# Optimization experiments

Measured on AMD Instinct MI355X. Metric: run time of the kernel, lower is better.

## Reference

```python
"""One inference step of a hybrid flow-matching backbone (Hymba-style parallel head groups:
bidirectional RWKV-7 time mixing + chunked gMLP spatial gating, SwiGLU channel mixer, adaLN
modulation, context as an un-noised prefix sharing the trunk weights).

Inputs:
  x_prompt    (BATCH, SEQ, D_MODEL)          context tokens of new requests (group i)
  x_sample    (DEC_BATCH, DEC_SEQ, D_MODEL)  noisy latent tokens on a GRID_W-wide grid (group ii)
  state_rwkv  (DEC_BATCH, DEPTH, 2, N_HEADS_A, HEAD_A, HEAD_A) cached final context-scan states
              of group (ii) (axis 2: 0 = forward scan, 1 = backward scan; matrix S[v, k])
  c           (DEC_BATCH, D_MODEL)           conditioning vector of the latent requests
  c_ctx       (D_MODEL,)                     learned conditioning vector for context tokens
  + per-layer weights stacked on a leading DEPTH axis.
Outputs (tuple):
  y_prompt        (BATCH, SEQ, D_MODEL)          context stream after the last layer + final RMSNorm
  y_sample        (DEC_BATCH, DEC_SEQ, D_MODEL)  latent stream after the last layer + final RMSNorm
  new_state_rwkv  (BATCH, DEPTH, 2, N_HEADS_A, HEAD_A, HEAD_A) final context-scan states per layer
"""
import jax, jax.numpy as jnp
from jax import lax

D_MODEL = 2048
BATCH = 16
SEQ = 256
DEPTH = 4
DEC_BATCH = 4
DEC_SEQ = 4096

GRID_W = 64
D_MIX = D_MODEL
D_A = D_MIX // 2
HEAD_A = 64
N_HEADS_A = D_A // HEAD_A
D_B = D_MIX - D_A
N_GROUPS_B = 8
HEAD_B = D_B // N_GROUPS_B
CHUNK = 128
DECAY_LORA = 64
A_LORA = 64
GATE_LORA = 160
C_SHIFT = 3 * D_A + DECAY_LORA + A_LORA + GATE_LORA
P_IN = C_SHIFT + 2 * D_B
D_FF = -(-8 * D_MODEL // (3 * 256)) * 256
RMS_EPS = 1e-6
GN_EPS = HEAD_A * 1e-5
LN_EPS = 1e-5
F32 = jnp.float32


def _rmsnorm(x, g):
    xf = x.astype(F32)
    y = xf * lax.rsqrt(jnp.mean(xf * xf, axis=-1, keepdims=True) + RMS_EPS)
    return (y * g).astype(x.dtype)


def _shift_context(p, mu):
    prev = jnp.pad(p[:, :-1], ((0, 0), (1, 0), (0, 0)))
    nxt = jnp.pad(p[:, 1:], ((0, 0), (0, 1), (0, 0)))
    return p + mu[0] * (prev - p) + mu[1] * (nxt - p)


def _shift_grid(p, mu):
    B, T, C = p.shape
    rows = T // GRID_W
    g = p.reshape(B, rows, GRID_W, C)
    left = jnp.pad(g[:, :, :-1], ((0, 0), (0, 0), (1, 0), (0, 0)))
    right = jnp.pad(g[:, :, 1:], ((0, 0), (0, 0), (0, 1), (0, 0)))
    up = jnp.pad(g[:, :-1], ((0, 0), (1, 0), (0, 0), (0, 0)))
    down = jnp.pad(g[:, 1:], ((0, 0), (0, 1), (0, 0), (0, 0)))
    out = g + mu[0] * (left - g) + mu[1] * (right - g) + mu[2] * (up - g) + mu[3] * (down - g)
    return out.reshape(B, T, C)


def _delta_scan(r, w, k, v, aa, bb, s0, reverse):
    xs = tuple(jnp.moveaxis(t, 1, 0) for t in (r, w, k, v, aa, bb))

    def step(S, inp):
        r_t, w_t, k_t, v_t, a_t, b_t = inp
        sa = jnp.einsum('bhvk,bhk->bhv', S, a_t)
        S = S * w_t[:, :, None, :] + sa[..., None] * b_t[:, :, None, :] + v_t[..., None] * k_t[:, :, None, :]
        return S, jnp.einsum('bhvk,bhk->bhv', S, r_t)

    s_fin, ys = lax.scan(step, s0, xs, reverse=reverse)
    return jnp.moveaxis(ys, 0, 1), s_fin


def _group_norm(y, w, b):
    mean = jnp.mean(y, axis=-1, keepdims=True)
    yc = y - mean
    var = jnp.mean(yc * yc, axis=-1, keepdims=True)
    return yc * lax.rsqrt(var + GN_EPS) * w + b


def _rwkv7_bidir(p, s0, lp):
    dtype = p.dtype
    p = p.astype(F32)
    B, T, _ = p.shape
    r, k, v, wd, ad, gd = jnp.split(
        p, [D_A, 2 * D_A, 3 * D_A, 3 * D_A + DECAY_LORA, 3 * D_A + DECAY_LORA + A_LORA], axis=-1)
    heads = lambda t: t.reshape(B, T, N_HEADS_A, HEAD_A)
    kk = heads(k * lp['k_k'])
    kk = kk * lax.rsqrt(jnp.maximum(jnp.sum(kk * kk, axis=-1, keepdims=True), 1e-24))
    gate = jax.nn.sigmoid(gd) @ lp['g2']
    rh, vh = heads(r), heads(v)
    wt = jnp.tanh(wd)
    out = jnp.zeros((B, T, N_HEADS_A, HEAD_A), F32)
    finals = []
    for d in range(2):
        w_log = -jax.nn.softplus(-(lp['w0'][d] + wt @ lp['w2'][d])) - 0.5
        decay = heads(jnp.exp(-jnp.exp(w_log)))
        a = jax.nn.sigmoid(lp['a0'][d] + ad @ lp['a2'][d])
        kd = heads(k * (1.0 + (a - 1.0) * lp['k_a']))
        y, s_fin = _delta_scan(rh, decay, kd, vh, -kk, kk * heads(a),
                               s0[:, d].astype(F32), reverse=(d == 1))
        out = out + _group_norm(y, lp['gn_w'], lp['gn_b']) \
            + jnp.sum(rh * kd * lp['r_k'], axis=-1, keepdims=True) * vh
        finals.append(s_fin)
    o = (out.reshape(B, T, D_A) * gate).astype(dtype)
    return o, jnp.stack(finals, axis=1)


def _chunk_gmlp(p, lp):
    dtype = p.dtype
    B, T, _ = p.shape
    u, v = jnp.split(p, 2, axis=-1)
    v = v.astype(F32).reshape(B, T // CHUNK, CHUNK, N_GROUPS_B, HEAD_B)
    mean = jnp.mean(v, axis=-1, keepdims=True)
    vc = v - mean
    v = vc * lax.rsqrt(jnp.mean(vc * vc, axis=-1, keepdims=True) + LN_EPS) * lp['gmlp_ln_g'] + lp['gmlp_ln_b']
    s = jnp.einsum('gij,bnjgd->bnigd', lp['w_spatial'], v) + lp['b_spatial'].T[:, :, None]
    return (u * s.reshape(B, T, D_B)).astype(dtype)


def _layer(x, mod, s0, shift_fn, lp):
    sh1, sc1, g1, sh2, sc2, g2 = jnp.split(mod, 6, axis=-1)
    h = _rmsnorm(x, lp['norm1_g']) * (1.0 + sc1) + sh1
    p = h @ lp['w_in']
    o_a, s_fin = _rwkv7_bidir(shift_fn(p[..., :C_SHIFT], lp['mu_shift']), s0, lp)
    o_b = _chunk_gmlp(jax.nn.gelu(p[..., C_SHIFT:]), lp)
    x = x + g1 * (jnp.concatenate([o_a, o_b], axis=-1) @ lp['w_out'])
    h = _rmsnorm(x, lp['norm2_g']) * (1.0 + sc2) + sh2
    ff = (jax.nn.silu(h @ lp['w_ffn_gate']) * (h @ lp['w_ffn_up'])) @ lp['w_ffn_down']
    return x + g2 * ff, s_fin


def setup_inputs(seed: int = 0) -> dict:
    key = jax.random.key(seed)
    ks = jax.random.split(key, 32)
    nrm = lambda k, shape, s: jax.random.normal(k, shape, F32) * s
    L = DEPTH
    return {
        'x_prompt': nrm(ks[0], (BATCH, SEQ, D_MODEL), 1.0),
        'x_sample': nrm(ks[1], (DEC_BATCH, DEC_SEQ, D_MODEL), 1.0),
        'state_rwkv': nrm(ks[2], (DEC_BATCH, DEPTH, 2, N_HEADS_A, HEAD_A, HEAD_A), 1.0),
        'c': nrm(ks[3], (DEC_BATCH, D_MODEL), 1.0),
        'c_ctx': nrm(ks[4], (D_MODEL,), 1.0),
        'w_mod': nrm(ks[5], (L, D_MODEL, 6 * D_MODEL), 0.5 * D_MODEL ** -0.5),
        'b_mod': nrm(ks[6], (L, 6 * D_MODEL), 0.02),
        'norm1_g': 1.0 + nrm(ks[7], (L, D_MODEL), 0.05),
        'w_in': nrm(ks[8], (L, D_MODEL, P_IN), D_MODEL ** -0.5),
        'mu_shift': jax.random.uniform(ks[9], (L, 4, C_SHIFT), F32, 0.0, 0.5),
        'w0': jax.random.uniform(ks[10], (L, 2, D_A), F32, -4.0, 1.0),
        'w2': nrm(ks[11], (L, 2, DECAY_LORA, D_A), 0.5 * DECAY_LORA ** -0.5),
        'a0': nrm(ks[12], (L, 2, D_A), 0.5),
        'a2': nrm(ks[13], (L, 2, A_LORA, D_A), 0.5 * A_LORA ** -0.5),
        'g2': nrm(ks[14], (L, GATE_LORA, D_A), GATE_LORA ** -0.5),
        'k_k': 0.85 + nrm(ks[15], (L, D_A), 0.05),
        'k_a': 1.0 + nrm(ks[16], (L, D_A), 0.05),
        'r_k': nrm(ks[17], (L, N_HEADS_A, HEAD_A), 0.1),
        'gn_w': 1.0 + nrm(ks[18], (L, N_HEADS_A, HEAD_A), 0.05),
        'gn_b': nrm(ks[19], (L, N_HEADS_A, HEAD_A), 0.02),
        'gmlp_ln_g': 1.0 + nrm(ks[20], (L, N_GROUPS_B, HEAD_B), 0.05),
        'gmlp_ln_b': nrm(ks[21], (L, N_GROUPS_B, HEAD_B), 0.02),
        'w_spatial': nrm(ks[22], (L, N_GROUPS_B, CHUNK, CHUNK), CHUNK ** -0.5),
        'b_spatial': 1.0 + nrm(ks[23], (L, N_GROUPS_B, CHUNK), 0.05),
        'w_out': nrm(ks[24], (L, D_MIX, D_MODEL), D_MIX ** -0.5),
        'norm2_g': 1.0 + nrm(ks[25], (L, D_MODEL), 0.05),
        'w_ffn_gate': nrm(ks[26], (L, D_MODEL, D_FF), D_MODEL ** -0.5),
        'w_ffn_up': nrm(ks[27], (L, D_MODEL, D_FF), D_MODEL ** -0.5),
        'w_ffn_down': nrm(ks[28], (L, D_FF, D_MODEL), D_FF ** -0.5),
        'final_norm_g': 1.0 + nrm(ks[29], (D_MODEL,), 0.05),
    }


def reference(x_prompt, x_sample, state_rwkv, c, c_ctx, w_mod, b_mod, norm1_g, w_in, mu_shift,
              w0, w2, a0, a2, g2, k_k, k_a, r_k, gn_w, gn_b, gmlp_ln_g, gmlp_ln_b, w_spatial,
              b_spatial, w_out, norm2_g, w_ffn_gate, w_ffn_up, w_ffn_down, final_norm_g):
    x_ctx = x_prompt
    x_lat = x_sample
    s0_ctx = jnp.zeros((x_prompt.shape[0], 2, N_HEADS_A, HEAD_A, HEAD_A), F32)
    ctx_states = []
    for l in range(DEPTH):
        lp = {
            'norm1_g': norm1_g[l], 'w_in': w_in[l], 'mu_shift': mu_shift[l],
            'w0': w0[l], 'w2': w2[l], 'a0': a0[l], 'a2': a2[l], 'g2': g2[l],
            'k_k': k_k[l], 'k_a': k_a[l], 'r_k': r_k[l], 'gn_w': gn_w[l], 'gn_b': gn_b[l],
            'gmlp_ln_g': gmlp_ln_g[l], 'gmlp_ln_b': gmlp_ln_b[l],
            'w_spatial': w_spatial[l], 'b_spatial': b_spatial[l], 'w_out': w_out[l],
            'norm2_g': norm2_g[l], 'w_ffn_gate': w_ffn_gate[l], 'w_ffn_up': w_ffn_up[l],
            'w_ffn_down': w_ffn_down[l],
        }
        mod_ctx = (jax.nn.silu(c_ctx) @ w_mod[l] + b_mod[l])[None, None, :]
        mod_lat = (jax.nn.silu(c) @ w_mod[l] + b_mod[l])[:, None, :]
        x_ctx, s_ctx = _layer(x_ctx, mod_ctx, s0_ctx, _shift_context, lp)
        ctx_states.append(s_ctx)
        x_lat, _ = _layer(x_lat, mod_lat, state_rwkv[:, l], _shift_grid, lp)
    new_state_rwkv = jnp.stack(ctx_states, axis=1).astype(x_prompt.dtype)
    y_prompt = _rmsnorm(x_ctx, final_norm_g)
    y_sample = _rmsnorm(x_lat, final_norm_g)
    return (y_prompt, y_sample, new_state_rwkv)
```

## Files before the change

### kernel.hip

```cpp
#include <hip/hip_runtime.h>
#include <cstdio>
#include <cstdint>

#ifndef PROBE_DUP
#define PROBE_DUP -1
#endif
#ifndef PROBE_SUB
#define PROBE_SUB 0
#endif
#ifndef MK_N_LAUNCHES
#define MK_N_LAUNCHES 1
#endif

namespace pg8 {
#define PG8_LAS __attribute__((address_space(3)))
typedef unsigned short bf16_t;
typedef short bf16x8 __attribute__((ext_vector_type(8)));
typedef float f32x4 __attribute__((ext_vector_type(4)));
typedef unsigned u32x4 __attribute__((ext_vector_type(4)));
constexpr int BM = 256, BK = 64, HALF = 128, HTB = HALF * BK * 2  , STAGE_BYTES = 8 * HTB, NXCD = 8, WGM = 8;

__host__ __device__ __forceinline__ int lds_byte(int r, int c) { const int st = (r >> 4) * 2 + (c >> 5), rr = r & 15, cc = c & 31, ob = rr * 64 + cc * 2; return st * 1024 + (ob ^ (((ob >> 9) & 1) << 5)); }
__host__ __device__ __forceinline__ void stage_rc(int b, int& R, int& C) { const int st = b / 1024, sb = b % 1024, swz = sb ^ (((sb >> 9) & 1) << 5); R = (st >> 1) * 16 + swz / 64; C = (st & 1) * 32 + (swz % 64) / 2; }
__host__ __device__ __forceinline__ int perm32(int rho) { const int n = rho >> 4, i = rho & 15; return 8 * (i >> 2) + 4 * n + (i & 3); }

struct Unit { int pm, pn, k0, nk, bh; };
struct Gemm { const bf16_t* A; const bf16_t* Bt; int M, N, K; };

struct StaticOrder {
    int nM, nN, nwg, G, c, nkt, full, rem;
    __host__ __device__ void init(int M, int N, int G_, int c_, int K_) { nM = M / BM; nN = N / BM; nwg = nM * nN; G = G_; c = c_; nkt = K_ / BK; full = nwg / G; rem = nwg - full * G; }
    __host__ __device__ bool next(int i, Unit& u) const {
        const long L = (long)i * G + c; if (L >= nwg) return false;
        int wgid = (int)L; { const int q = nwg / NXCD, r = nwg % NXCD, xcd = wgid % NXCD, off = wgid / NXCD; wgid = (xcd < r ? xcd * (q + 1) : r * (q + 1) + (xcd - r) * q) + off; }
        const int nig = WGM * nN, gid = wgid / nig, fm = gid * WGM, gsz = (nM - fm) < WGM ? (nM - fm) : WGM;
        u.pm = fm + ((wgid % nig) % gsz); u.pn = (wgid % nig) / gsz; u.k0 = 0; u.nk = nkt; u.bh = -1;
#if defined(__HIP_DEVICE_COMPILE__)
        u.pm = __builtin_amdgcn_readfirstlane(u.pm); u.pn = __builtin_amdgcn_readfirstlane(u.pn);
#endif
        return true;
    }
    __device__ __forceinline__ void a_ready(const Unit&) const {}
    __device__ __forceinline__ void done(const Unit&) const {}
};
struct FullRoundsOrder : StaticOrder {
    __host__ __device__ bool split() const { return rem > 0 && 2 * rem <= G; }
    __host__ __device__ bool next(int i, Unit& u) const { if (split() && i >= full) return false; return StaticOrder::next(i, u); }
};
struct TailHalfOrder : StaticOrder {
    __host__ __device__ bool next(int i, Unit& u) const {
        if (!(rem > 0 && 2 * rem <= G) || i > 0 || c >= 2 * rem) return false;
        StaticOrder t = *this; t.c = c >> 1; if (!t.StaticOrder::next(full, u)) return false;
        u.bh = c & 1; return true;
    }
};

__device__ __forceinline__ unsigned cvt_pk_bf16(float lo, float hi) { unsigned r; asm volatile("v_cvt_pk_bf16_f32 %0, %1, %2" : "=v"(r) : "v"(lo), "v"(hi)); return r; }

template <class Epi, class Sched, bool ALIGN_EPI = false, bool SP2 = false, bool HALFB = false>
__device__ __forceinline__ void gemm_phase(PG8_LAS unsigned char* lds, const Gemm g, const Sched& S, const Epi& E, int wid) {
    asm volatile("" : "+s"(wid)); int lane; asm volatile("v_mbcnt_lo_u32_b32 %0, -1, 0\n\tv_mbcnt_hi_u32_b32 %0, -1, %0" : "=v"(lane));
    const int tid = wid * 64 + lane, wr = wid >> 2, wc = wid & 3, fr = lane & 15, fq = lane >> 4;
    const int K = g.K;
    unsigned voffA[2], voffB[2];
#pragma unroll
    for (int i = 0; i < 2; ++i) { int R, C; stage_rc(tid * 16 + i * 8192, R, C); const int Rb = Epi::PERM ? ((R & ~31) + perm32(R & 31)) : R;
        voffA[i] = (unsigned)(R * K + C) * 2u; voffB[i] = (unsigned)(Rb * K + C) * 2u; }
    const size_t kstep = (size_t)(BK * 2);
    const size_t hstep = (size_t)HALF * K * 2;
    const size_t tstep = 2 * hstep;
    const size_t bhs = HALFB ? 0 : hstep;
    const unsigned ldsw = (unsigned)wid * 1024u;
    const int aoff = lds_byte(wr * 64 + fr, fq * 8), boff = lds_byte(wc * 32 + fr, fq * 8);
#define PG8_SA(b, h) (((b) * 2 + (h)) * HTB)
#define PG8_SB(b, h) ((4 + (b) * 2 + (h)) * HTB)
#define PG8_STAGE(bufoff, gbase, voff) do { _Pragma("unroll") for (int _i = 0; _i < 2; ++_i) \
        __builtin_amdgcn_global_load_lds((const unsigned*)((const char*)(gbase) + (voff)[_i]), (PG8_LAS unsigned*)(lds + (bufoff) + ldsw + _i * 8192), 16, 0, 0); } while (0)
#define PG8_LDA(dst, b, h) do { _Pragma("unroll") for (int m = 0; m < 4; ++m) _Pragma("unroll") for (int k = 0; k < 2; ++k) dst[m][k] = *(const PG8_LAS bf16x8*)(lds + PG8_SA(b, h) + aoff + m * 2048 + k * 1024); } while (0)
#define PG8_LDB(dst, b, h) do { _Pragma("unroll") for (int n = 0; n < 2; ++n) _Pragma("unroll") for (int k = 0; k < 2; ++k) dst[n][k] = *(const PG8_LAS bf16x8*)(lds + PG8_SB(b, h) + boff + n * 2048 + k * 1024); } while (0)
#define PG8_MMA(ai, bj, At, Bt) do { __builtin_amdgcn_s_setprio(1); _Pragma("unroll") for (int m = 0; m < 4; ++m) _Pragma("unroll") for (int n = 0; n < 2; ++n) _Pragma("unroll") for (int k = 0; k < 2; ++k) \
        acc[ai][bj][m][n] = __builtin_amdgcn_mfma_f32_16x16x32_bf16(Bt[n][k], At[m][k], acc[ai][bj][m][n], 0, 0, 0); __builtin_amdgcn_s_setprio(0); } while (0)
#define PG8_WAIT_V(n) asm volatile("s_waitcnt vmcnt(" #n ")" ::: "memory")
#define PG8_WAIT_L(n) asm volatile("s_waitcnt lgkmcnt(" #n ")" ::: "memory")
#define PG8_BAR __builtin_amdgcn_s_barrier()
#define PG8_SCHED __builtin_amdgcn_sched_barrier(0)
    Unit cur, nxt; int ui = 0;
    if (!S.next(0, cur)) return;
    f32x4 acc[2][2][4][2];
#pragma unroll
    for (int a = 0; a < 2; ++a)
#pragma unroll
        for (int b = 0; b < 2; ++b)
#pragma unroll
            for (int m = 0; m < 4; ++m)
#pragma unroll
                for (int n = 0; n < 2; ++n) acc[a][b][m][n] = (f32x4){0.f, 0.f, 0.f, 0.f};
    bf16x8 At[4][2], B0[2][2], B1[2][2];
    const char* cA = (const char*)g.A + (size_t)cur.pm * tstep + (size_t)cur.k0 * kstep; const char* cB = (const char*)g.Bt + (size_t)cur.pn * tstep + (size_t)cur.k0 * kstep + (HALFB ? (size_t)cur.bh * hstep : 0);
    S.a_ready(cur);
    if constexpr (SP2) {
        PG8_STAGE(PG8_SB(0, 0), cB, voffB); PG8_STAGE(PG8_SB(0, 1), cB + bhs, voffB); PG8_STAGE(PG8_SA(0, 0), cA, voffA); PG8_STAGE(PG8_SA(0, 1), cA + hstep, voffA);
        if (wr == 1) PG8_BAR;
        PG8_WAIT_V(2); PG8_BAR;
        PG8_STAGE(PG8_SB(1, 0), cB + kstep, voffB); PG8_STAGE(PG8_SA(1, 0), cA + kstep, voffA); PG8_STAGE(PG8_SB(1, 1), cB + bhs + kstep, voffB);
        PG8_WAIT_V(6); PG8_BAR;
    } else {
        PG8_STAGE(PG8_SB(0, 0), cB, voffB); PG8_STAGE(PG8_SA(0, 0), cA, voffA); PG8_STAGE(PG8_SB(0, 1), cB + bhs, voffB); PG8_STAGE(PG8_SA(0, 1), cA + hstep, voffA);
        if (wr == 1) PG8_BAR;
        PG8_WAIT_V(4); PG8_BAR;
        PG8_STAGE(PG8_SB(1, 0), cB + kstep, voffB); PG8_STAGE(PG8_SA(1, 0), cA + kstep, voffA); PG8_STAGE(PG8_SB(1, 1), cB + bhs + kstep, voffB);
        PG8_WAIT_V(6); PG8_BAR;
    }
    for (;;) {
        const bool has_next = S.next(ui + 1, nxt);
        const char* nA = has_next ? (const char*)g.A + (size_t)nxt.pm * tstep + (size_t)nxt.k0 * kstep : cA; const char* nB = has_next ? (const char*)g.Bt + (size_t)nxt.pn * tstep + (size_t)nxt.k0 * kstep + (HALFB ? (size_t)nxt.bh * hstep : 0) : cB;
        const int nt = cur.nk;
        for (int t = 0; t < nt; t += 2) {
            const bool last = (t == nt - 2);
            const char* a1 = cA + (size_t)(t + 1) * kstep;
            const char* a2 = last ? nA : cA + (size_t)(t + 2) * kstep; const char* b2 = last ? nB : cB + (size_t)(t + 2) * kstep;
            const char* a3 = a2 + kstep; const char* b3 = b2 + kstep;
            if (last && has_next) S.a_ready(nxt);
            if constexpr (SP2) {
            PG8_LDB(B0, 0, 0); if constexpr (!HALFB) PG8_LDB(B1, 0, 1); PG8_SCHED; PG8_LDA(At, 0, 0); PG8_STAGE(PG8_SA(1, 1), a1 + hstep, voffA);
            PG8_WAIT_V(8); PG8_WAIT_L(0); PG8_BAR; PG8_MMA(0, 0, At, B0); if constexpr (!HALFB) PG8_MMA(0, 1, At, B1); PG8_BAR; PG8_SCHED;
            PG8_LDA(At, 0, 1); PG8_STAGE(PG8_SB(0, 0), b2, voffB); PG8_STAGE(PG8_SB(0, 1), b2 + bhs, voffB); PG8_STAGE(PG8_SA(0, 0), a2, voffA);
            PG8_WAIT_V(8); PG8_WAIT_L(0); PG8_BAR; PG8_MMA(1, 0, At, B0); if constexpr (!HALFB) PG8_MMA(1, 1, At, B1); PG8_BAR; PG8_SCHED;
            PG8_LDB(B0, 1, 0); if constexpr (!HALFB) PG8_LDB(B1, 1, 1); PG8_SCHED; PG8_LDA(At, 1, 0); PG8_STAGE(PG8_SA(0, 1), a2 + hstep, voffA);
            PG8_WAIT_V(8); PG8_WAIT_L(0); PG8_BAR; PG8_MMA(0, 0, At, B0); if constexpr (!HALFB) PG8_MMA(0, 1, At, B1); PG8_BAR; PG8_SCHED;
            PG8_LDA(At, 1, 1); PG8_STAGE(PG8_SB(1, 0), b3, voffB); PG8_STAGE(PG8_SB(1, 1), b3 + bhs, voffB); PG8_STAGE(PG8_SA(1, 0), a3, voffA);
            PG8_WAIT_V(8); PG8_WAIT_L(0); PG8_BAR; PG8_MMA(1, 0, At, B0); if constexpr (!HALFB) PG8_MMA(1, 1, At, B1); PG8_BAR; PG8_SCHED;
            } else {
            PG8_LDB(B0, 0, 0); PG8_SCHED; PG8_LDA(At, 0, 0); PG8_STAGE(PG8_SA(1, 1), a1 + hstep, voffA);
            PG8_WAIT_L(8); PG8_BAR; PG8_WAIT_L(0); PG8_MMA(0, 0, At, B0); PG8_BAR; PG8_SCHED;
            PG8_LDB(B1, 0, 1); PG8_STAGE(PG8_SB(0, 0), b2, voffB);
            PG8_BAR; PG8_WAIT_L(0); PG8_MMA(0, 1, At, B1); PG8_BAR;
            PG8_LDA(At, 0, 1); PG8_STAGE(PG8_SA(0, 0), a2, voffA);
            PG8_BAR; PG8_WAIT_L(0); PG8_MMA(1, 0, At, B0); PG8_BAR; PG8_SCHED;
            PG8_STAGE(PG8_SB(0, 1), b2 + bhs, voffB);
            PG8_WAIT_V(6); PG8_BAR; PG8_MMA(1, 1, At, B1); PG8_BAR;
            PG8_LDB(B0, 1, 0); PG8_SCHED; PG8_LDA(At, 1, 0); PG8_STAGE(PG8_SA(0, 1), a2 + hstep, voffA);
            PG8_WAIT_L(8); PG8_BAR; PG8_WAIT_L(0); PG8_MMA(0, 0, At, B0); PG8_BAR; PG8_SCHED;
            PG8_LDB(B1, 1, 1); PG8_STAGE(PG8_SB(1, 0), b3, voffB);
            PG8_BAR; PG8_WAIT_L(0); PG8_MMA(0, 1, At, B1); PG8_BAR;
            PG8_LDA(At, 1, 1); PG8_STAGE(PG8_SA(1, 0), a3, voffA);
            PG8_BAR; PG8_WAIT_L(0); PG8_MMA(1, 0, At, B0); PG8_BAR; PG8_SCHED;
            PG8_STAGE(PG8_SB(1, 1), b3 + bhs, voffB);
            PG8_WAIT_V(6); PG8_BAR; PG8_MMA(1, 1, At, B1); PG8_BAR;
            }
        }
        if constexpr (ALIGN_EPI) { if (wr == 0) PG8_BAR; }
        E(acc, cur, wr, wc, fr, fq); S.done(cur);
        if (!has_next) break;
#pragma unroll
        for (int a = 0; a < 2; ++a)
#pragma unroll
            for (int b = 0; b < 2; ++b)
#pragma unroll
                for (int m = 0; m < 4; ++m)
#pragma unroll
                    for (int n = 0; n < 2; ++n) acc[a][b][m][n] = (f32x4){0.f, 0.f, 0.f, 0.f};
        cur = nxt; cA = nA; cB = nB; ++ui;
        if constexpr (ALIGN_EPI) { if (wr == 1) PG8_BAR; }
    }
    PG8_WAIT_V(0);
    if constexpr (!ALIGN_EPI) { if (wr == 0) PG8_BAR; }
    PG8_BAR;
#undef PG8_SA
#undef PG8_SB
#undef PG8_STAGE
#undef PG8_LDA
#undef PG8_LDB
#undef PG8_MMA
#undef PG8_WAIT_V
#undef PG8_WAIT_L
#undef PG8_BAR
#undef PG8_SCHED
}
}

constexpr int NWAVES = 8;
constexpr int D = 2048, MCTX = 4096, MLAT = 16384, M = MCTX + MLAT, NL = 4;
constexpr int DA = 1024, NH = 16, DB = 1024, NG = 8, HB = 128;
constexpr int LW = 64, LAA = 64, LGT = 160;
constexpr int CSH = 3 * DA + LW + LAA + LGT;
constexpr int PIN = CSH + 2 * DB;
constexpr int PINP = 5632;
constexpr int DFF = 5632, NGU = 2 * DFF;
constexpr int MODW = 6 * D;
constexpr float RMS_EPS = 1e-6f, GN_EPS = 64.0f * 1e-5f, LN_EPS = 1e-5f;

constexpr size_t MiB = 1u << 20;
constexpr size_t WS_CTL = 0, CTL_ZERO_BYTES = 1 * MiB;
constexpr size_t WS_MOD = 1 * MiB;
constexpr size_t WS_W2T = 2 * MiB;
constexpr size_t WS_A2T = 3 * MiB;
constexpr size_t WS_G2T = 4 * MiB;
constexpr size_t WS_WSP = 6 * MiB;
constexpr size_t WS_BONUS = 7 * MiB;
constexpr size_t SZ_WIN = (size_t)PINP * D * 2, SZ_WOUT = (size_t)D * D * 2, SZ_WGU = (size_t)NGU * D * 2, SZ_WD = (size_t)D * DFF * 2;
constexpr size_t WS_WIN = 16 * MiB;
constexpr size_t WS_WOUT = WS_WIN + NL * SZ_WIN;
constexpr size_t WS_WGU = WS_WOUT + NL * SZ_WOUT;
constexpr size_t WS_WD = WS_WGU + NL * SZ_WGU;
constexpr size_t WS_H = WS_WD + NL * SZ_WD;
constexpr size_t WS_O = WS_H + (size_t)M * D * 2;
constexpr size_t WS_P = WS_O + (size_t)M * D * 2;
constexpr size_t WS_PS = WS_P + (size_t)M * PINP * 2;
constexpr size_t SZ_T16 = (size_t)M * DA * 2;
constexpr size_t WS_GATE = WS_PS + (size_t)M * CSH * 2;
constexpr size_t SZ_CH = (size_t)(M / 64) * NH * 2 * 8192;
constexpr size_t WS_PST = WS_GATE + SZ_T16;
constexpr size_t WS_NCT = WS_PST + SZ_CH;
constexpr size_t WS_PYT = WS_NCT + SZ_CH;
constexpr size_t WS_QYT = WS_PYT + SZ_CH;
constexpr size_t WS_VTG = WS_QYT + SZ_CH;
constexpr size_t WS_SC = WS_VTG + SZ_CH;
constexpr size_t WS_LORA = WS_SC + SZ_CH;
constexpr size_t WS_X = WS_LORA + (size_t)M * 288 * 2;
constexpr size_t WS_END1 = WS_X + (size_t)M * D * 2;
constexpr size_t WS_HID = WS_GATE;
constexpr size_t WS_END = WS_END1 > WS_HID + (size_t)M * DFF * 2 ? WS_END1 : WS_HID + (size_t)M * DFF * 2;
constexpr int CW_BAR = 4096;
constexpr int CW_SPLIT = 16384;
static_assert((CW_SPLIT + NL * 640 * 64) * 4 <= (int)CTL_ZERO_BYTES, "control words inside the memset region");

constexpr int RING_BYTES = 131072;
constexpr int LDSCTL_OFF = 15 * 9216, MISC_OFF = LDSCTL_OFF + 320;
constexpr int LDS_BYTES = 147456;

#define GAS __attribute__((address_space(1)))
#define LAS __attribute__((address_space(3)))
typedef unsigned short bf16;
typedef float f32x4 __attribute__((ext_vector_type(4)));
typedef float f32x2 __attribute__((ext_vector_type(2)));
typedef short bf16x8 __attribute__((ext_vector_type(8)));
typedef unsigned u32x4 __attribute__((ext_vector_type(4)));
typedef unsigned u32x2 __attribute__((ext_vector_type(2)));
#define LDS_WAIT() asm volatile("s_waitcnt lgkmcnt(0)" ::: "memory")
#define VM_WAIT() asm volatile("s_waitcnt vmcnt(0)" ::: "memory")
__device__ __forceinline__ unsigned f2bf(float f) { unsigned u = __builtin_bit_cast(unsigned, f); return (u + 0x7fffu + ((u >> 16) & 1u)) >> 16; }
typedef __bf16 bf16x2_t __attribute__((ext_vector_type(2)));
__device__ __forceinline__ unsigned pk2(float lo, float hi) { return __builtin_bit_cast(unsigned, __builtin_convertvector((f32x2){lo, hi}, bf16x2_t)); }
__device__ __forceinline__ float bf2f(unsigned short b) { return __uint_as_float(((unsigned)b) << 16); }
__device__ __forceinline__ void unpack8(const u32x4 q, float (&f)[8]) {
    f[0] = __uint_as_float(q.x << 16); f[1] = __uint_as_float(q.x & 0xffff0000u); f[2] = __uint_as_float(q.y << 16); f[3] = __uint_as_float(q.y & 0xffff0000u);
    f[4] = __uint_as_float(q.z << 16); f[5] = __uint_as_float(q.z & 0xffff0000u); f[6] = __uint_as_float(q.w << 16); f[7] = __uint_as_float(q.w & 0xffff0000u); }
__device__ __forceinline__ u32x4 pack8(const float (&f)[8]) { u32x4 o; o.x = pk2(f[0], f[1]); o.y = pk2(f[2], f[3]); o.z = pk2(f[4], f[5]); o.w = pk2(f[6], f[7]); return o; }
__device__ __forceinline__ float fsigmoid(float x) { return __builtin_amdgcn_rcpf(1.0f + __expf(-x)); }
__device__ __forceinline__ float ftanh(float x) { return 1.0f - 2.0f * __builtin_amdgcn_rcpf(1.0f + __expf(2.0f * x)); }
__device__ __forceinline__ float gelu_tanh(float x) { const float u = 1.5957691216057308f * (x + 0.044715f * x * x * x); return x * __builtin_amdgcn_rcpf(1.0f + __expf(-u)); }
__device__ __forceinline__ int hw_lane() { int l; asm volatile("v_mbcnt_lo_u32_b32 %0, -1, 0\n\tv_mbcnt_hi_u32_b32 %0, -1, %0" : "=v"(l)); return l; }
#define SHX(v, X) __int_as_float(__builtin_amdgcn_ds_bpermute((lane ^ (X)) << 2, __float_as_int(v)))
#define WAVE_SUM(v) do { v += SHX(v, 1); v += SHX(v, 2); v += SHX(v, 4); v += SHX(v, 8); v += SHX(v, 16); v += SHX(v, 32); } while (0)

#define PH_LOCALS(F) int wave = (F).wave; asm volatile("" : "+s"(wave)); const int lane = hw_lane(); const int tid = wave * 64 + lane; \
    int bx = (F).bx, G = (F).G; asm volatile("" : "+s"(bx), "+s"(G)); (void)lane; (void)tid;
#define PH_LAYER(l) asm volatile("" : "+s"(l))

#define XB_TMO      128
#define XB_XCNT(j)  (256  + 64 * (j))
#define XB_XSUB(j)  (1280 + 64 * (j))
#define XB_XGEN(j)  (2304 + 64 * (j))
#define XB_TOP      3328
#define XB_TOPGEN   3392
#define XCD_BAR_WORDS 3456
#define XB_SPIN_CAP (1u << 18)

__device__ __forceinline__ unsigned xb_ld(unsigned* p)              { return __hip_atomic_load(p, __ATOMIC_RELAXED, __HIP_MEMORY_SCOPE_AGENT); }
__device__ __forceinline__ unsigned xb_add(unsigned* p, unsigned v) { return __hip_atomic_fetch_add(p, v, __ATOMIC_RELAXED, __HIP_MEMORY_SCOPE_AGENT); }
__device__ __forceinline__ unsigned xb_xcc_id() { return (unsigned)__builtin_amdgcn_s_getreg((3 << 11) | 20) & 0xFu; }
#define XB_SPIN(cond, bar) do { unsigned _sp = 0; while (cond) { __builtin_amdgcn_s_sleep(1); \
    if ((++_sp & 255u) == 0u) { if (xb_ld(&(bar)[XB_TMO])) break; if (_sp > XB_SPIN_CAP) { atomicAdd(&(bar)[XB_TMO], 1u); break; } } } } while (0)

struct XcdBarrier {
    unsigned* bar; unsigned x;
    volatile LAS unsigned* st;
};
__device__ __forceinline__ XcdBarrier xcd_barrier_post(unsigned* bar, volatile LAS unsigned* st) {
    XcdBarrier b; b.bar = bar; b.x = xb_xcc_id(); b.st = st;
    if (threadIdx.x == 0) (void)xb_add(&bar[XB_XCNT(b.x)], 1u);
    return b;
}
__device__ __forceinline__ void xcd_barrier_complete(unsigned* bar, unsigned x, unsigned& nloc, unsigned& nx) {
    const unsigned G = gridDim.x * gridDim.y * gridDim.z;
    unsigned sum, cnt, mine, sp = 0u;
    for (;;) {
        sum = 0u; cnt = 0u; mine = 0u;
#pragma unroll
        for (unsigned j = 0; j < 16; ++j) { const unsigned c = xb_ld(&bar[XB_XCNT(j)]); sum += c; cnt += (c > 0u) ? 1u : 0u; mine = (j == x) ? c : mine; }
        if (sum == G) break;
        __builtin_amdgcn_s_sleep(1);
        if ((++sp & 255u) == 0u) { if (xb_ld(&bar[XB_TMO])) break; if (sp > XB_SPIN_CAP) { atomicAdd(&bar[XB_TMO], 1u); break; } }
    }
    nloc = mine > 0u ? mine : 1u; nx = cnt > 0u ? cnt : 1u;
}
__device__ __forceinline__ void xcd_barrier(const XcdBarrier& b) {
    asm volatile("s_waitcnt vmcnt(0)" ::: "memory");
    __syncthreads();
    if (threadIdx.x == 0) {
        unsigned* bar = b.bar;
        __builtin_amdgcn_s_waitcnt(0);
        unsigned nloc = b.st[0], nx = b.st[1];
        if (nloc == 0u) { xcd_barrier_complete(bar, b.x, nloc, nx); b.st[0] = nloc; b.st[1] = nx; }
        const unsigned old = xb_add(&bar[XB_XSUB(b.x)], 1u);
        const unsigned gen = old / nloc;
        if (old + 1u == (gen + 1u) * nloc) {
            __builtin_amdgcn_fence(__ATOMIC_RELEASE, "agent");
            asm volatile("s_waitcnt vmcnt(0)" ::: "memory");
            const unsigned og = xb_add(&bar[XB_TOP], 1u);
            const unsigned tg = og / nx;
            if (og + 1u == (tg + 1u) * nx) xb_add(&bar[XB_TOPGEN], 1u);
            else XB_SPIN(xb_ld(&bar[XB_TOPGEN]) == tg, bar);
            __builtin_amdgcn_fence(__ATOMIC_ACQUIRE, "agent");
            xb_add(&bar[XB_XGEN(b.x)], 1u);
            asm volatile("s_waitcnt vmcnt(0)" ::: "memory");
        } else {
            XB_SPIN(xb_ld(&bar[XB_XGEN(b.x)]) == gen, bar);
            __builtin_amdgcn_fence(__ATOMIC_ACQUIRE, "agent");
            asm volatile("s_waitcnt vmcnt(0)" ::: "memory");
        }
    }
    __syncthreads();
}

struct Args {
    const float* in[30];
    float* out; unsigned char* ws;
    int ph_lo, ph_hi, li, pad;
};
enum { I_XP = 0, I_XS, I_STATE, I_C, I_CCTX, I_WMOD, I_BMOD, I_N1G, I_WIN, I_MU, I_W0, I_W2, I_A0, I_A2, I_G2, I_KK, I_KA, I_RK, I_GNW, I_GNB, I_LNG, I_LNB, I_WSP, I_BSP, I_WOUT, I_N2G, I_WG, I_WU, I_WD, I_FNG };

struct Frame {
    LAS unsigned char* lds;
    int tid, lane, wave, G, bx;
    const float* const* in;
    float* out; unsigned char* ws;
};

struct EpiP {
    static constexpr bool PERM = true, AFTER_DRAIN = false;
    bf16* O; int ldc; int gelu_from;
    __device__ __forceinline__ void operator()(const f32x4 (&acc)[2][2][4][2], const pg8::Unit& u, int wr, int wc, int fr, int fq) const {
        const int row0 = u.pm * 256 + wr * 64 + fr, col0 = u.pn * 256 + wc * 32 + 8 * fq;
#pragma unroll
        for (int ai = 0; ai < 2; ++ai)
#pragma unroll
            for (int m = 0; m < 4; ++m) { bf16* rowp = O + (size_t)(row0 + ai * 128 + m * 16) * ldc + col0;
#pragma unroll
                for (int bj = 0; bj < 2; ++bj) { f32x4 v0 = acc[ai][bj][m][0], v1 = acc[ai][bj][m][1];
                    if (col0 + bj * 128 >= gelu_from) {
#pragma unroll
                        for (int j = 0; j < 4; ++j) { v0[j] = gelu_tanh(v0[j]); v1[j] = gelu_tanh(v1[j]); } }
                    u32x4 w; w.x = pg8::cvt_pk_bf16(v0[0], v0[1]); w.y = pg8::cvt_pk_bf16(v0[2], v0[3]); w.z = pg8::cvt_pk_bf16(v1[0], v1[1]); w.w = pg8::cvt_pk_bf16(v1[2], v1[3]);
                    *(u32x4*)(rowp + bj * 128) = w; } }
    }
};
struct EpiRes {
    static constexpr bool PERM = false, AFTER_DRAIN = false;
    const float* xlo; const float* xhi; const bf16* xb_in; bf16* xb_out; const float* modl; int goff;
    __device__ __forceinline__ void operator()(const f32x4 (&acc)[2][2][4][2], const pg8::Unit& u, int wr, int wc, int fr, int fq) const {
        const int pm = u.pm; const int midx = pm < 16 ? 0 : 1 + ((pm - 16) >> 4);
        const float* gv = modl + (size_t)midx * MODW + goff;
        const bool f32in = xb_in == nullptr;
        const float* base = pm < 16 ? xlo + (size_t)pm * 256 * D : xhi + (size_t)(pm - 16) * 256 * D;
        const bf16* bbase = xb_in + (size_t)pm * 256 * D;
        bf16* ob = xb_out + (size_t)pm * 256 * D;
        const bool half = u.bh >= 0;
        const int col0 = u.pn * 256 + (u.bh > 0 ? 128 : 0) + wc * 32 + 4 * fq;
        f32x4 gvv[2][2];
#pragma unroll
        for (int bj = 0; bj < 2; ++bj)
#pragma unroll
            for (int n = 0; n < 2; ++n) gvv[bj][n] = (bj == 1 && half) ? (f32x4){0.f, 0.f, 0.f, 0.f} : *(const f32x4*)(gv + col0 + bj * 128 + n * 16);
        const size_t rbase = (size_t)(wr * 64 + fr) * D + col0;
        u32x4 xr[8][2][2];
#define ER_LOAD(g_) do { const size_t off_ = rbase + (size_t)(((g_) >> 2) * 128 + ((g_) & 3) * 16) * D; \
            _Pragma("unroll") for (int bj = 0; bj < 2; ++bj) { if (bj == 1 && half) continue; _Pragma("unroll") for (int n = 0; n < 2; ++n) { \
                if (f32in) xr[g_][bj][n] = *(const u32x4*)(base + off_ + bj * 128 + n * 16); \
                else { const u32x2 t_ = *(const u32x2*)(bbase + off_ + bj * 128 + n * 16); xr[g_][bj][n].x = t_.x; xr[g_][bj][n].y = t_.y; } } } } while (0)
        ER_LOAD(0); ER_LOAD(1); ER_LOAD(2);
        asm volatile("" ::: "memory");
#pragma unroll
        for (int g = 0; g < 8; ++g) { const int ai = g >> 2, m = g & 3; const size_t off = rbase + (size_t)(ai * 128 + m * 16) * D;
#pragma unroll
            for (int bj = 0; bj < 2; ++bj) { if (bj == 1 && half) continue;
#pragma unroll
                for (int n = 0; n < 2; ++n) { const u32x4 r = xr[g][bj][n];
                    const f32x4 xo = f32in ? (f32x4){__uint_as_float(r.x), __uint_as_float(r.y), __uint_as_float(r.z), __uint_as_float(r.w)}
                                           : (f32x4){__uint_as_float(r.x << 16), __uint_as_float(r.x & 0xffff0000u), __uint_as_float(r.y << 16), __uint_as_float(r.y & 0xffff0000u)};
                    const f32x4 xn = xo + gvv[bj][n] * acc[ai][bj][m][n];
                    u32x2 w; w.x = pg8::cvt_pk_bf16(xn[0], xn[1]); w.y = pg8::cvt_pk_bf16(xn[2], xn[3]); *(u32x2*)(ob + off + bj * 128 + n * 16) = w; } }
            asm volatile("" ::: "memory");
            if (g + 3 < 8) { ER_LOAD(g + 3); }
            asm volatile("" ::: "memory"); }
#undef ER_LOAD
    }
};
struct EpiSwi {
    static constexpr bool PERM = true, AFTER_DRAIN = false;
    bf16* O; int ldc;
    __device__ __forceinline__ void operator()(const f32x4 (&acc)[2][2][4][2], const pg8::Unit& u, int wr, int wc, int fr, int fq) const {
        const int row0 = u.pm * 256 + wr * 64 + fr, col0 = u.pn * 128 + wc * 32 + 8 * fq;
#pragma unroll
        for (int ai = 0; ai < 2; ++ai)
#pragma unroll
            for (int m = 0; m < 4; ++m) { bf16* rowp = O + (size_t)(row0 + ai * 128 + m * 16) * ldc + col0;
                float h[8];
#pragma unroll
                for (int n = 0; n < 2; ++n)
#pragma unroll
                    for (int j = 0; j < 4; ++j) { const float gt = acc[ai][0][m][n][j], up = acc[ai][1][m][n][j]; h[n * 4 + j] = gt * fsigmoid(gt) * up; }
                u32x4 w; w.x = pg8::cvt_pk_bf16(h[0], h[1]); w.y = pg8::cvt_pk_bf16(h[2], h[3]); w.z = pg8::cvt_pk_bf16(h[4], h[5]); w.w = pg8::cvt_pk_bf16(h[6], h[7]);
                *(u32x4*)rowp = w; }
    }
};

template <int MAP>
__device__ __forceinline__ void tr_item(const float* W, int K, int N, bf16* WT, LAS float* scr, int item, int lane) {
    const int nblk = N / 32, kb = item / nblk, nb = item % nblk, k0 = 64 * kb, n0 = 32 * nb;
#pragma unroll 8
    for (int i = 0; i < 32; ++i) { const int kk = 2 * i + (lane >> 5); scr[kk * 33 + (lane & 31)] = W[(size_t)(k0 + kk) * N + n0 + (lane & 31)]; }
    LDS_WAIT(); asm volatile("" ::: "memory");
    const int c = lane & 7;
#pragma unroll
    for (int j = 0; j < 4; ++j) { const int n = (lane >> 3) + 8 * j; const LAS float* s = scr + (8 * c) * 33 + n;
        u32x4 o; o.x = pk2(s[0 * 33], s[1 * 33]); o.y = pk2(s[2 * 33], s[3 * 33]); o.z = pk2(s[4 * 33], s[5 * 33]); o.w = pk2(s[6 * 33], s[7 * 33]);
        const int nn = n0 + n; const int orow = MAP == 0 ? nn : (256 * (nn >> 7) + (nn & 127) + (MAP == 2 ? 128 : 0));
        *(u32x4*)(WT + (size_t)orow * K + k0 + 8 * c) = o; }
    LDS_WAIT(); asm volatile("" ::: "memory");
}
__device__ __forceinline__ void p0_prologue(Frame& F) {
    PH_LOCALS(F);
    LAS float* scr = (LAS float*)(F.lds + wave * 16384);
    const int gw = bx * NWAVES + wave, NGW = G * NWAVES;
    constexpr int I_IN = (D / 64) * (PIN / 32), I_OUT = (D / 64) * (D / 32), I_GU = (D / 64) * (DFF / 32), I_DN = (DFF / 64) * (D / 32);
    constexpr int PL = I_IN + I_OUT + 2 * I_GU + I_DN;
    for (int it = gw; it < NL * PL; it += NGW) {
        const int l = it / PL; int r = it % PL;
        if (r < I_IN) { tr_item<0>(F.in[I_WIN] + (size_t)l * D * PIN, D, PIN, (bf16*)(F.ws + WS_WIN + l * SZ_WIN), scr, r, lane); continue; } r -= I_IN;
        if (r < I_OUT) { tr_item<0>(F.in[I_WOUT] + (size_t)l * D * D, D, D, (bf16*)(F.ws + WS_WOUT + l * SZ_WOUT), scr, r, lane); continue; } r -= I_OUT;
        if (r < I_GU) { tr_item<1>(F.in[I_WG] + (size_t)l * D * DFF, D, DFF, (bf16*)(F.ws + WS_WGU + l * SZ_WGU), scr, r, lane); continue; } r -= I_GU;
        if (r < I_GU) { tr_item<2>(F.in[I_WU] + (size_t)l * D * DFF, D, DFF, (bf16*)(F.ws + WS_WGU + l * SZ_WGU), scr, r, lane); continue; } r -= I_GU;
        tr_item<0>(F.in[I_WD] + (size_t)l * DFF * D, DFF, D, (bf16*)(F.ws + WS_WD + l * SZ_WD), scr, r, lane);
    }
    const int gt = bx * 512 + tid, NGT = G * 512;
    { constexpr int PADV = (PINP - PIN) * D * 2 / 16;
      for (int i = gt; i < NL * PADV; i += NGT) { const int l = i / PADV, r = i % PADV; ((u32x4*)(F.ws + WS_WIN + l * SZ_WIN + (size_t)PIN * D * 2))[r] = (u32x4){0u, 0u, 0u, 0u}; } }
    { bf16* w2t = (bf16*)(F.ws + WS_W2T); bf16* a2t = (bf16*)(F.ws + WS_A2T); bf16* g2t = (bf16*)(F.ws + WS_G2T); bf16* wsp = (bf16*)(F.ws + WS_WSP);
      for (int i = gt; i < NL * 2 * 1024 * 64; i += NGT) { const int k = i & 63, n = (i >> 6) & 1023, ld = i >> 16;
          w2t[i] = (bf16)f2bf(F.in[I_W2][((size_t)ld * 64 + k) * 1024 + n]); a2t[i] = (bf16)f2bf(F.in[I_A2][((size_t)ld * 64 + k) * 1024 + n]); }
      for (int i = gt; i < NL * 1024 * 160; i += NGT) { const int k = i % 160, n = (i / 160) & 1023, l = i / (160 * 1024);
          g2t[i] = (bf16)f2bf(F.in[I_G2][((size_t)l * 160 + k) * 1024 + n]); }
      for (int i = gt; i < NL * 8 * 128 * 128; i += NGT) wsp[i] = (bf16)f2bf(F.in[I_WSP][i]); }
    __syncthreads();
    { LAS float* sv = (LAS float*)F.lds;
      LAS float* red = (LAS float*)(F.lds + 40960);
      for (int i = tid; i < 5 * D; i += 512) { const int r = i / D, k = i % D; const float c = r == 0 ? F.in[I_CCTX][k] : F.in[I_C][(r - 1) * D + k]; sv[i] = c * fsigmoid(c); }
      __syncthreads();
      float* mod = (float*)(F.ws + WS_MOD);
      const int c4 = tid & 15, kg = tid >> 4;
      for (int item = bx; item < NL * (MODW / 64); item += G) {
          const int l = item / (MODW / 64), n0 = (item % (MODW / 64)) * 64;
          const float* W = F.in[I_WMOD] + (size_t)l * D * MODW + n0 + 4 * c4;
          f32x4 a[5];
#pragma unroll
          for (int r = 0; r < 5; ++r) a[r] = (f32x4){0.f, 0.f, 0.f, 0.f};
#pragma unroll 4
          for (int i = 0; i < 64; ++i) { const int k = i * 32 + kg; const f32x4 w = *(const f32x4*)(W + (size_t)k * MODW);
#pragma unroll
              for (int r = 0; r < 5; ++r) a[r] += w * sv[r * D + k]; }
#pragma unroll
          for (int r = 0; r < 5; ++r) *(LAS f32x4*)(red + (kg * 5 + r) * 64 + 4 * c4) = a[r];
          __syncthreads();
          if (tid < 320) { const int r = tid >> 6, n = tid & 63; float s = 0.f;
#pragma unroll 8
              for (int g = 0; g < 32; ++g) s += red[(g * 5 + r) * 64 + n];
              mod[((size_t)l * 5 + r) * MODW + n0 + n] = s + F.in[I_BMOD][(size_t)l * MODW + n0 + n]; }
          __syncthreads();
      } }
}

__device__ __forceinline__ void p_adaln(Frame& F, int l, int which, const float* xlo, const float* xhi, const bf16* xb) {
    PH_LOCALS(F); PH_LAYER(l);
    const int gw = bx * NWAVES + wave, NGW = G * NWAVES;
    const float* ng = (which == 0 ? F.in[I_N1G] : F.in[I_N2G]) + (size_t)l * D;
    const int shoff = which == 0 ? 0 : 3 * D, scoff = shoff + D;
    const float* mod = (const float*)(F.ws + WS_MOD);
    bf16* H = (bf16*)(F.ws + WS_H);
    const int rpw = (M + NGW - 1) / NGW, rbeg = gw * rpw, rend = rbeg + rpw < M ? rbeg + rpw : M;
    f32x4 ca[8], cb[8]; int mcur = -1;
    if (xb == nullptr) {
        f32x4 nx[8];
#define AL_ROWPTR(row_) ((row_) < MCTX ? xlo + (size_t)(row_) * D : xhi + (size_t)((row_) - MCTX) * D)
        if (rbeg < rend) { const float* xr = AL_ROWPTR(rbeg);
#pragma unroll
            for (int j = 0; j < 8; ++j) nx[j] = *(const f32x4*)(xr + 4 * lane + 256 * j); }
        for (int row = rbeg; row < rend; ++row) {
            const int midx = row < MCTX ? 0 : 1 + ((row - MCTX) >> 12);
            if (midx != mcur) { mcur = midx; const float* md = mod + ((size_t)l * 5 + midx) * MODW;
#pragma unroll
                for (int j = 0; j < 8; ++j) { const int c = 4 * lane + 256 * j; ca[j] = *(const f32x4*)(ng + c) * (*(const f32x4*)(md + scoff + c) + 1.0f); cb[j] = *(const f32x4*)(md + shoff + c); } }
            f32x4 v[8]; float ss = 0.f;
#pragma unroll
            for (int j = 0; j < 8; ++j) { v[j] = nx[j]; ss += (v[j].x * v[j].x + v[j].y * v[j].y) + (v[j].z * v[j].z + v[j].w * v[j].w); }
            { const int nr = row + 1 < rend ? row + 1 : row; const float* xr = AL_ROWPTR(nr);
#pragma unroll
              for (int j = 0; j < 8; ++j) nx[j] = *(const f32x4*)(xr + 4 * lane + 256 * j); }
            WAVE_SUM(ss); const float rstd = 1.0f / sqrtf(ss * (1.0f / D) + RMS_EPS);
#pragma unroll
            for (int j = 0; j < 8; ++j) { const int c = 4 * lane + 256 * j;
                const f32x4 o = v[j] * rstd * ca[j] + cb[j];
                u32x2 w; w.x = pk2(o.x, o.y); w.y = pk2(o.z, o.w);
                *(u32x2*)(H + (size_t)row * D + c) = w; }
        }
#undef AL_ROWPTR
    } else {
        u32x4 nx[4];
        if (rbeg < rend) { const bf16* xr = xb + (size_t)rbeg * D;
#pragma unroll
            for (int j = 0; j < 4; ++j) nx[j] = *(const u32x4*)(xr + 8 * lane + 512 * j); }
        for (int row = rbeg; row < rend; ++row) {
            const int midx = row < MCTX ? 0 : 1 + ((row - MCTX) >> 12);
            if (midx != mcur) { mcur = midx; const float* md = mod + ((size_t)l * 5 + midx) * MODW;
#pragma unroll
                for (int j = 0; j < 8; ++j) { const int c = 8 * lane + 512 * (j >> 1) + 4 * (j & 1); ca[j] = *(const f32x4*)(ng + c) * (*(const f32x4*)(md + scoff + c) + 1.0f); cb[j] = *(const f32x4*)(md + shoff + c); } }
            float v[4][8]; float ss = 0.f;
#pragma unroll
            for (int j = 0; j < 4; ++j) { unpack8(nx[j], v[j]);
#pragma unroll
                for (int e = 0; e < 8; ++e) ss += v[j][e] * v[j][e]; }
            { const int nr = row + 1 < rend ? row + 1 : row; const bf16* xr = xb + (size_t)nr * D;
#pragma unroll
              for (int j = 0; j < 4; ++j) nx[j] = *(const u32x4*)(xr + 8 * lane + 512 * j); }
            WAVE_SUM(ss); const float rstd = 1.0f / sqrtf(ss * (1.0f / D) + RMS_EPS);
#pragma unroll
            for (int j = 0; j < 4; ++j) { float o[8];
#pragma unroll
                for (int e = 0; e < 4; ++e) { o[e] = v[j][e] * rstd * ca[2 * j][e] + cb[2 * j][e]; o[4 + e] = v[j][4 + e] * rstd * ca[2 * j + 1][e] + cb[2 * j + 1][e]; }
                *(u32x4*)(H + (size_t)row * D + 8 * lane + 512 * j) = pack8(o); }
        }
    }
}

__device__ __forceinline__ void load_shifted8(const bf16* P, const float* mu, int row, int col, float (&o)[8]) {
    float g[8]; unpack8(*(const u32x4*)(P + (size_t)row * PINP + col), g);
    float a[8];
#pragma unroll
    for (int j = 0; j < 8; ++j) a[j] = g[j];
    int nrow[4]; bool has[4]; int nn;
    if (row < MCTX) { const int t = row & 255; nn = 2; nrow[0] = row - 1; has[0] = t > 0; nrow[1] = row + 1; has[1] = t < 255; nrow[2] = row; has[2] = false; nrow[3] = row; has[3] = false; }
    else { const int t = (row - MCTX) & 4095, gc = t & 63, gr = t >> 6; nn = 4;
        nrow[0] = row - 1; has[0] = gc > 0; nrow[1] = row + 1; has[1] = gc < 63; nrow[2] = row - 64; has[2] = gr > 0; nrow[3] = row + 64; has[3] = gr < 63; }
#pragma unroll
    for (int q = 0; q < 4; ++q) {
        if (q < nn) {
            float nb[8];
            if (has[q]) unpack8(*(const u32x4*)(P + (size_t)nrow[q] * PINP + col), nb);
            else {
#pragma unroll
                for (int j = 0; j < 8; ++j) nb[j] = 0.f; }
            const f32x4 m0 = *(const f32x4*)(mu + q * CSH + col), m1 = *(const f32x4*)(mu + q * CSH + col + 4);
#pragma unroll
            for (int j = 0; j < 4; ++j) { a[j] += m0[j] * (nb[j] - g[j]); a[4 + j] += m1[j] * (nb[4 + j] - g[4 + j]); }
        }
    }
#pragma unroll
    for (int j = 0; j < 8; ++j) o[j] = a[j];
}
__device__ __forceinline__ void p_shift(Frame& F, int l) {
    PH_LOCALS(F); PH_LAYER(l);
    const bf16* P = (const bf16*)(F.ws + WS_P); bf16* PS = (bf16*)(F.ws + WS_PS); bf16* LORA = (bf16*)(F.ws + WS_LORA);
    const float* mu = F.in[I_MU] + (size_t)l * 4 * CSH;
    constexpr int CG = CSH / 8;
    if (tid >= CG) return;
    const int col = tid * 8; const int act = (col >= 3 * DA && col < 3 * DA + LW) ? 1 : (col >= 3 * DA + LW + LAA ? 2 : 0);
    f32x2 m[4][4];
#pragma unroll
    for (int q = 0; q < 4; ++q) { const f32x4 a = *(const f32x4*)(mu + q * CSH + col), b = *(const f32x4*)(mu + q * CSH + col + 4); m[q][0] = (f32x2){a[0], a[1]}; m[q][1] = (f32x2){a[2], a[3]}; m[q][2] = (f32x2){b[0], b[1]}; m[q][3] = (f32x2){b[2], b[3]}; }
#define SH_UNPK(q_, v_) do { v_[0] = (f32x2){__uint_as_float((q_).x << 16), __uint_as_float((q_).x & 0xffff0000u)}; v_[1] = (f32x2){__uint_as_float((q_).y << 16), __uint_as_float((q_).y & 0xffff0000u)}; \
        v_[2] = (f32x2){__uint_as_float((q_).z << 16), __uint_as_float((q_).z & 0xffff0000u)}; v_[3] = (f32x2){__uint_as_float((q_).w << 16), __uint_as_float((q_).w & 0xffff0000u)}; } while (0)
#define SH_STORE(row_, a_) do { float o_[8] = {a_[0].x, a_[0].y, a_[1].x, a_[1].y, a_[2].x, a_[2].y, a_[3].x, a_[3].y}; \
        if (act == 1) { _Pragma("unroll") for (int jx = 0; jx < 8; ++jx) o_[jx] = ftanh(o_[jx]); } else if (act == 2) { _Pragma("unroll") for (int jx = 0; jx < 8; ++jx) o_[jx] = fsigmoid(o_[jx]); } \
        if (col >= 3 * DA) { const int cgl = (col - 3 * DA) >> 3; *(u32x4*)(LORA + ((((size_t)((row_) >> 4) * 9 + (cgl >> 2)) * 64 + 16 * (cgl & 3) + ((row_) & 15)) << 3)) = pack8(o_); } \
        else *(u32x4*)(PS + (size_t)(row_) * CSH + col) = pack8(o_); } while (0)
    const u32x4 Z4 = (u32x4){0u, 0u, 0u, 0u};
    { f32x2 c0[4];
#pragma unroll
      for (int e = 0; e < 4; ++e) c0[e] = (f32x2){1.f, 1.f} - ((m[0][e] + m[1][e]) + (m[2][e] + m[3][e]));
      for (int u = bx; u < 256; u += G) {
          const int gc = u & 63; const bf16* pc = P + ((size_t)MCTX + (size_t)(u >> 6) * 4096 + gc) * PINP + col;
          const int rowb = MCTX + (u >> 6) * 4096 + gc;
          u32x4 up = Z4, cur = *(const u32x4*)pc;
          for (int g0 = 0; g0 < 64; g0 += 4) {
              u32x4 dn[4], lf[4], rt[4];
#pragma unroll
              for (int i = 0; i < 4; ++i) { const int gr = g0 + i; const bf16* pr = pc + (size_t)gr * 64 * PINP;
                  dn[i] = gr < 63 ? *(const u32x4*)(pr + (size_t)64 * PINP) : Z4; lf[i] = gc > 0 ? *(const u32x4*)(pr - PINP) : Z4; rt[i] = gc < 63 ? *(const u32x4*)(pr + PINP) : Z4; }
#pragma unroll
              for (int i = 0; i < 4; ++i) { f32x2 g[4], a[4], nb[4]; SH_UNPK(cur, g);
#pragma unroll
                  for (int e = 0; e < 4; ++e) a[e] = c0[e] * g[e];
                  SH_UNPK(lf[i], nb);
#pragma unroll
                  for (int e = 0; e < 4; ++e) a[e] += m[0][e] * nb[e];
                  SH_UNPK(rt[i], nb);
#pragma unroll
                  for (int e = 0; e < 4; ++e) a[e] += m[1][e] * nb[e];
                  SH_UNPK(up, nb);
#pragma unroll
                  for (int e = 0; e < 4; ++e) a[e] += m[2][e] * nb[e];
                  SH_UNPK(dn[i], nb);
#pragma unroll
                  for (int e = 0; e < 4; ++e) a[e] += m[3][e] * nb[e];
                  const int row = rowb + (g0 + i) * 64; SH_STORE(row, a);
                  up = cur; cur = dn[i]; }
          }
      } }
    { f32x2 c0[4];
#pragma unroll
      for (int e = 0; e < 4; ++e) c0[e] = (f32x2){1.f, 1.f} - (m[0][e] + m[1][e]);
      const int rpw = (MCTX + G - 1) / G, rbeg = bx * rpw, rend = rbeg + rpw < MCTX ? rbeg + rpw : MCTX;
      if (rbeg < rend) {
          const bf16* pc = P + (size_t)rbeg * PINP + col;
          u32x4 prev = (rbeg & 255) ? *(const u32x4*)(pc - PINP) : Z4, cur = *(const u32x4*)pc;
          for (int row = rbeg; row < rend; ++row) { const bf16* pr = P + (size_t)row * PINP + col;
              const u32x4 nxt = (row & 255) != 255 ? *(const u32x4*)(pr + PINP) : Z4;
              f32x2 g[4], a[4], nb[4]; SH_UNPK(cur, g);
#pragma unroll
              for (int e = 0; e < 4; ++e) a[e] = c0[e] * g[e];
              SH_UNPK(prev, nb);
#pragma unroll
              for (int e = 0; e < 4; ++e) a[e] += m[0][e] * nb[e];
              SH_UNPK(nxt, nb);
#pragma unroll
              for (int e = 0; e < 4; ++e) a[e] += m[1][e] * nb[e];
              SH_STORE(row, a);
              prev = (row & 255) != 255 ? cur : Z4; cur = ((row & 255) != 255 || row + 1 >= rend) ? nxt : *(const u32x4*)(pr + PINP); }
      } }
#undef SH_UNPK
#undef SH_STORE
}

#define F4Z ((f32x4){0.f, 0.f, 0.f, 0.f})
__device__ __forceinline__ u32x2 pk4(const f32x4 a) { u32x2 w; w.x = pk2(a[0], a[1]); w.y = pk2(a[2], a[3]); return w; }
#define LBAR() do { asm volatile("s_waitcnt lgkmcnt(0)" ::: "memory"); __builtin_amdgcn_s_barrier(); asm volatile("" ::: "memory"); } while (0)
constexpr int VTS = 136;
typedef short s16x4g __attribute__((ext_vector_type(4)));
__device__ __forceinline__ bf16x8 frag_tr_ld(const LAS bf16* X, int ld, int kbase, int c0, int fr, int fq) {
    const LAS bf16* p = X + (kbase + 8 * fq + (fr >> 2)) * ld + c0 + 4 * (fr & 3);
    const s16x4g lo = __builtin_amdgcn_ds_read_tr16_b64_v4i16((LAS s16x4g*)p);
    const s16x4g hi = __builtin_amdgcn_ds_read_tr16_b64_v4i16((LAS s16x4g*)(p + 4 * ld));
    return (bf16x8){lo[0], lo[1], lo[2], lo[3], hi[0], hi[1], hi[2], hi[3]};
}
__device__ __forceinline__ void p_gmlp(Frame& F, int l, int slot, int nslots) {
    PH_LOCALS(F); PH_LAYER(l); (void)bx; (void)G;
    const bf16* P = (const bf16*)(F.ws + WS_P); bf16* O = (bf16*)(F.ws + WS_O);
    const bf16* wsp = (const bf16*)(F.ws + WS_WSP) + (size_t)l * 8 * 128 * 128;
    LAS bf16* VN = (LAS bf16*)F.lds;
    LAS bf16* ST = (LAS bf16*)(F.lds + 34816);
    const int fr = lane & 15, fq = lane >> 4;
    constexpr int NIT = (M / 128) * NG;
    const int jrow = tid >> 2, q4 = tid & 3;
    u32x4 pvv[4]; f32x4 lgv[8], lbv[8]; bf16x8 bw[4]; float bsp = 0.f; int gcur = -1;
#define GM_ISSUE(item_) do { const bf16* src_ = P + (size_t)(((item_) >> 3) * 128 + jrow) * PINP + CSH + DB + 128 * ((item_) & 7) + 32 * q4; \
        _Pragma("unroll") for (int i_ = 0; i_ < 4; ++i_) pvv[i_] = *(const u32x4*)(src_ + 8 * i_); } while (0)
    if (slot < 0) return;
    LBAR();
    if (slot < NIT) GM_ISSUE(slot);
    for (int item = slot; item < NIT; item += nslots) {
        const int cb = item >> 3, g = item & 7, R0 = cb * 128;
        u32x4 pu[4]; { const bf16* up = P + (size_t)(R0 + jrow) * PINP + CSH + 128 * g + 32 * q4;
#pragma unroll
            for (int i = 0; i < 4; ++i) pu[i] = *(const u32x4*)(up + 8 * i); }
        if (g != gcur) { gcur = g; const bf16* wa = wsp + ((size_t)g * 128 + 16 * wave + fr) * 128 + 8 * fq;
#pragma unroll
            for (int ks = 0; ks < 4; ++ks) bw[ks] = *(const bf16x8*)(wa + 32 * ks);
            bsp = F.in[I_BSP][((size_t)l * 8 + g) * 128 + jrow];
            const float* lg = F.in[I_LNG] + ((size_t)l * 8 + g) * 128 + 32 * q4; const float* lb = F.in[I_LNB] + ((size_t)l * 8 + g) * 128 + 32 * q4;
#pragma unroll
            for (int i = 0; i < 8; ++i) { lgv[i] = *(const f32x4*)(lg + 4 * i); lbv[i] = *(const f32x4*)(lb + 4 * i); } }
        { float v[32];
#pragma unroll
          for (int i = 0; i < 4; ++i) { float f[8]; unpack8(pvv[i], f);
#pragma unroll
              for (int jj = 0; jj < 8; ++jj) v[8 * i + jj] = f[jj]; }
          float s = 0.f;
#pragma unroll
          for (int i = 0; i < 32; ++i) s += v[i];
          s += SHX(s, 1); s += SHX(s, 2);
          const float mean = s * (1.0f / 128.0f); float qq = 0.f;
#pragma unroll
          for (int i = 0; i < 32; ++i) { v[i] -= mean; qq += v[i] * v[i]; }
          qq += SHX(qq, 1); qq += SHX(qq, 2);
          const float rstd = 1.0f / sqrtf(qq * (1.0f / 128.0f) + LN_EPS);
#pragma unroll
          for (int i = 0; i < 4; ++i) { float o[8]; const f32x4 g0 = lgv[2 * i], g1 = lgv[2 * i + 1], b0 = lbv[2 * i], b1 = lbv[2 * i + 1];
#pragma unroll
              for (int jj = 0; jj < 4; ++jj) { o[jj] = v[8 * i + jj] * rstd * g0[jj] + b0[jj]; o[4 + jj] = v[8 * i + 4 + jj] * rstd * g1[jj] + b1[jj]; }
              *(LAS u32x4*)(VN + jrow * VTS + 32 * q4 + 8 * i) = pack8(o); } }
        if (item + nslots < NIT) GM_ISSUE(item + nslots);
        LBAR();
#pragma unroll
        for (int mt = 0; mt < 8; ++mt) { f32x4 acc = F4Z;
#pragma unroll
            for (int ks = 0; ks < 4; ++ks) acc = __builtin_amdgcn_mfma_f32_16x16x32_bf16(frag_tr_ld(VN, VTS, 32 * ks, 16 * mt, fr, fq), bw[ks], acc, 0, 0, 0);
            *(LAS u32x2*)(ST + (16 * wave + fr) * VTS + 16 * mt + 4 * fq) = pk4(acc); }
        LBAR();
        { bf16* op = O + (size_t)(R0 + jrow) * D + DA + 128 * g + 32 * q4;
#pragma unroll
          for (int i = 0; i < 4; ++i) { float sv[8], uv[8], o[8]; unpack8(*(const LAS u32x4*)(ST + jrow * VTS + 32 * q4 + 8 * i), sv); unpack8(pu[i], uv);
#pragma unroll
              for (int jj = 0; jj < 8; ++jj) o[jj] = uv[jj] * (sv[jj] + bsp);
              *(u32x4*)(op + 8 * i) = pack8(o); } }
    }
    LBAR();
#undef GM_ISSUE
}

constexpr int T16B = 9216, LD16 = 72, LD32 = 68;
#define SLOT(i) ((LAS bf16*)(lds + (i) * T16B))
#define SLOTF(i) ((LAS float*)(lds + (i) * T16B))
template <int NK>
__device__ __forceinline__ f32x4 tile_mm(const LAS bf16* A, int lda, const LAS bf16* B, int ldb, int fr, int fq, f32x4 acc) {
#pragma unroll
    for (int ks = 0; ks < NK; ++ks) { const bf16x8 a = *(const LAS bf16x8*)(A + fr * lda + 8 * fq + 32 * ks); const bf16x8 b = *(const LAS bf16x8*)(B + fr * ldb + 8 * fq + 32 * ks);
        acc = __builtin_amdgcn_mfma_f32_16x16x32_bf16(a, b, acc, 0, 0, 0); }
    return acc;
}
__device__ __forceinline__ void st_nat(LAS bf16* dst, int n0, int m0, int fr, int fq, const f32x4 a) { *(LAS u32x2*)(dst + (n0 + fr) * LD16 + m0 + 4 * fq) = pk4(a); }
__device__ __forceinline__ void st_rm(LAS bf16* dst, int n0, int m0, int fr, int fq, const f32x4 a) {
#pragma unroll
    for (int r = 0; r < 4; ++r) dst[(m0 + 4 * fq + r) * LD16 + n0 + fr] = (bf16)f2bf(a[r]); }
__device__ __forceinline__ f32x4 ld4bf(const LAS bf16* p) { const u32x2 w = *(const LAS u32x2*)p; return (f32x4){__uint_as_float(w.x << 16), __uint_as_float(w.x & 0xffff0000u), __uint_as_float(w.y << 16), __uint_as_float(w.y & 0xffff0000u)}; }

__device__ __forceinline__ int fm_off(int n0, int m0, int fr, int fq) { return ((((n0 >> 4) * 2 + (m0 >> 5)) * 64 + (2 * ((m0 >> 4) & 1) + (fq >> 1)) * 16 + fr) << 3) + 4 * (fq & 1); }
typedef short s16x4 __attribute__((ext_vector_type(4)));
__device__ __forceinline__ bf16x8 frag_tr(const LAS bf16* X, int kbase, int c0, int fr, int fq) {
    const LAS bf16* p = X + (kbase + 8 * fq + (fr >> 2)) * LD16 + c0 + 4 * (fr & 3);
    const s16x4 lo = __builtin_amdgcn_ds_read_tr16_b64_v4i16((LAS s16x4*)p);
    const s16x4 hi = __builtin_amdgcn_ds_read_tr16_b64_v4i16((LAS s16x4*)(p + 4 * LD16));
    return (bf16x8){lo[0], lo[1], lo[2], lo[3], hi[0], hi[1], hi[2], hi[3]};
}
__device__ __forceinline__ bf16x8 frag_rm(const LAS bf16* X, int r0, int ks, int fr, int fq) { return *(const LAS bf16x8*)(X + (r0 + fr) * LD16 + 8 * fq + 32 * ks); }
__device__ __forceinline__ f32x4 mm2(const bf16x8 (&a)[2], const bf16x8 (&b)[2], f32x4 acc) {
    acc = __builtin_amdgcn_mfma_f32_16x16x32_bf16(a[0], b[0], acc, 0, 0, 0); return __builtin_amdgcn_mfma_f32_16x16x32_bf16(a[1], b[1], acc, 0, 0, 0); }
__device__ __forceinline__ bf16x8 as_frag(const u32x4 q) { return __builtin_bit_cast(bf16x8, q); }

__device__ __forceinline__ void p_chunkA(Frame& F, int l) {
    PH_LOCALS(F); PH_LAYER(l);
    LAS unsigned char* lds = F.lds;
    const int lane0 = lane, lane00 = lane;
#define STG int lane_ = lane0; asm volatile("" : "+v"(lane_)); const int lane = lane_, fr = lane_ & 15, fq = lane_ >> 4, tid = wave * 64 + lane_, mt = wave >> 1, m0 = 16 * mt, np = (wave & 1) * 2; \
    (void)lane; (void)fr; (void)fq; (void)tid; (void)mt; (void)m0; (void)np;
    const bf16* PS = (const bf16*)(F.ws + WS_PS);
    const bf16* w2t = (const bf16*)(F.ws + WS_W2T) + (size_t)l * 2 * 1024 * 64;
    const bf16* a2t = (const bf16*)(F.ws + WS_A2T) + (size_t)l * 2 * 1024 * 64;
    const bf16* g2t = (const bf16*)(F.ws + WS_G2T) + (size_t)l * 1024 * 160;
    bf16* GATE = (bf16*)(F.ws + WS_GATE); float* BONUS = (float*)(F.ws + WS_BONUS);
    LAS float* gC = (LAS float*)(lds + 14 * T16B);
    LAS float* BT = (LAS float*)(lds + 14 * T16B + 256);
    u32x4 pf_w[2], pf_a[2], pf_g[5], pf_r, pf_k, pf_v; bf16x8 Bg[2][5], Bw[2][2], Ba[2][2]; float biw[2], bia[2];
#define CA_ISSUE(item_, d_) do { const int ci_ = (item_) >> 4, h_ = (item_) & 15, R0_ = ci_ * 64; int lane0 = lane00; asm volatile("" : "+v"(lane0)); \
        const bf16* arow_ = (const bf16*)(F.ws + WS_LORA) + ((((size_t)(R0_ >> 4) + (wave >> 1)) * 9 * 64 + lane0) << 3); \
        pf_w[0] = *(const u32x4*)arow_; pf_w[1] = *(const u32x4*)(arow_ + 512); pf_a[0] = *(const u32x4*)(arow_ + 1024); pf_a[1] = *(const u32x4*)(arow_ + 1536); \
        if ((d_) == 0) { _Pragma("unroll") for (int ks_ = 0; ks_ < 5; ++ks_) { pf_g[ks_] = *(const u32x4*)(arow_ + 2048 + 512 * ks_); \
            _Pragma("unroll") for (int nn_ = 0; nn_ < 2; ++nn_) Bg[nn_][ks_] = *(const bf16x8*)(g2t + (size_t)(64 * h_ + 16 * ((wave & 1) * 2 + nn_) + (lane0 & 15)) * 160 + 8 * (lane0 >> 4) + 32 * ks_); } } \
        _Pragma("unroll") for (int nn_ = 0; nn_ < 2; ++nn_) { const int n_ = 64 * h_ + 16 * ((wave & 1) * 2 + nn_) + (lane0 & 15); \
            biw[nn_] = F.in[I_W0][((size_t)l * 2 + (d_)) * DA + n_]; bia[nn_] = F.in[I_A0][((size_t)l * 2 + (d_)) * DA + n_]; \
            _Pragma("unroll") for (int ks_ = 0; ks_ < 2; ++ks_) { Bw[nn_][ks_] = *(const bf16x8*)(w2t + ((size_t)(d_) * 1024 + n_) * 64 + 8 * (lane0 >> 4) + 32 * ks_); Ba[nn_][ks_] = *(const bf16x8*)(a2t + ((size_t)(d_) * 1024 + n_) * 64 + 8 * (lane0 >> 4) + 32 * ks_); } } \
        const int tid_ = wave * 64 + lane0, tau_ = tid_ >> 3, pos_ = (d_) ? 63 - tau_ : tau_; const bf16* rrow_ = PS + (size_t)(R0_ + pos_) * CSH + 64 * h_ + (tid_ & 7) * 8; \
        pf_r = *(const u32x4*)rrow_; pf_k = *(const u32x4*)(rrow_ + DA); pf_v = *(const u32x4*)(rrow_ + 2 * DA); } while (0)
    if (bx < (M / 64) * NH) CA_ISSUE(bx, 0);
    int hcur = -1;
    LAS float* HC = (LAS float*)(lds + 14 * T16B + 1280);
    for (int item = bx; item < (M / 64) * NH; item += G) {
        const int ci = item >> 4, h = item & 15, R0 = ci * 64;
        { (void)hcur;
            LBAR();
            { const int t_ = wave * 64 + lane0; if (t_ < 192) { const int w_ = t_ >> 6, c_ = t_ & 63; HC[t_] = (w_ == 0 ? F.in[I_KK] : (w_ == 1 ? F.in[I_KA] : F.in[I_RK]))[(size_t)l * DA + 64 * h + c_]; } } }
#pragma unroll
        for (int d = 0; d < 2; ++d) {
            const size_t qi = ((size_t)ci * 16 + h) * 2 + d;
            const bf16x8 cBw[2][2] = {{Bw[0][0], Bw[0][1]}, {Bw[1][0], Bw[1][1]}}, cBa[2][2] = {{Ba[0][0], Ba[0][1]}, {Ba[1][0], Ba[1][1]}}; const float cbw[2] = {biw[0], biw[1]}, cba[2] = {bia[0], bia[1]};
            u32x4 cw[2] = {pf_w[0], pf_w[1]}, ca[2] = {pf_a[0], pf_a[1]}, cg[5] = {pf_g[0], pf_g[1], pf_g[2], pf_g[3], pf_g[4]}; const u32x4 cr = pf_r, ck = pf_k, cv = pf_v;
            for (int repA = 0; repA < (PROBE_SUB == 1 ? 2 : 1); ++repA) {
            { STG; LAS float* AL = SLOTF(5); LAS float* LW = SLOTF(7);
              bf16x8 aw[2], aa[2];
#pragma unroll
              for (int ks = 0; ks < 2; ++ks) { aw[ks] = as_frag(cw[ks]); aa[ks] = as_frag(ca[ks]); }
#pragma unroll
              for (int nn = 0; nn < 2; ++nn) { const int nl = 16 * (np + nn) + fr, n = 64 * h + nl;
                  const f32x4 accw = mm2(aw, cBw[nn], F4Z), acca = mm2(aa, cBa[nn], F4Z);
                  const float biasw = cbw[nn], biasa = cba[nn]; (void)n;
                  float lw[4], c[4];
#pragma unroll
                  for (int r = 0; r < 4; ++r) lw[r] = -0.8750345269f * fsigmoid(biasw + accw[r]);
                  if (d == 0) { c[0] = lw[0]; c[1] = c[0] + lw[1]; c[2] = c[1] + lw[2]; c[3] = c[2] + lw[3]; }
                  else { c[3] = lw[3]; c[2] = c[3] + lw[2]; c[1] = c[2] + lw[1]; c[0] = c[1] + lw[0]; }
                  const float tot = d == 0 ? c[3] : c[0];
                  const float t1 = SHX(tot, 16), t2 = SHX(tot, 32), t3 = SHX(tot, 48);
                  float off;
                  { const int sg = d ? -1 : 1, q1 = fq ^ 1, q2 = fq ^ 2, q3 = fq ^ 3;
                    const int k1 = (sg * (q1 - fq)) >> 31, k2 = (sg * (q2 - fq)) >> 31, k3 = (sg * (q3 - fq)) >> 31;
                    off = (__int_as_float(__float_as_int(t1) & k1) + __int_as_float(__float_as_int(t2) & k2)) + __int_as_float(__float_as_int(t3) & k3); }
#pragma unroll
                  for (int r = 0; r < 4; ++r) { const int pos = m0 + 4 * fq + r, tau = d ? 63 - pos : pos;
                      LW[tau * LD32 + nl] = c[r] + off; AL[tau * LD32 + nl] = fsigmoid(biasa + acca[r]); }
                  if (fq == 0) BT[(d ? 3 - mt : mt) * 64 + nl] = (tot + t1) + (t2 + t3); }
              if (d == 0) {
                  bf16x8 ag[5];
#pragma unroll
                  for (int ks = 0; ks < 5; ++ks) ag[ks] = as_frag(cg[ks]);
#pragma unroll
                  for (int nn = 0; nn < 2; ++nn) { const int n = 64 * h + 16 * (np + nn) + fr; f32x4 acc = F4Z;
#pragma unroll
                      for (int ks = 0; ks < 5; ++ks) acc = __builtin_amdgcn_mfma_f32_16x16x32_bf16(ag[ks], Bg[nn][ks], acc, 0, 0, 0);
#pragma unroll
                      for (int r = 0; r < 4; ++r) SLOT(11)[(m0 + 4 * fq + r) * LD16 + 16 * (np + nn) + fr] = (bf16)f2bf(acc[r]); (void)n; } } }
            LBAR();
            { STG; const LAS float* AL = SLOTF(5); const LAS float* LW = SLOTF(7);
              const int tau = tid >> 3, c8 = (tid & 7) * 8, pos = d ? 63 - tau : tau, row = R0 + pos, blk = wave >> 1;
              f32x2 r[4], k[4];
              { const u32x4 q = cr; r[0] = (f32x2){__uint_as_float(q.x << 16), __uint_as_float(q.x & 0xffff0000u)}; r[1] = (f32x2){__uint_as_float(q.y << 16), __uint_as_float(q.y & 0xffff0000u)};
                r[2] = (f32x2){__uint_as_float(q.z << 16), __uint_as_float(q.z & 0xffff0000u)}; r[3] = (f32x2){__uint_as_float(q.w << 16), __uint_as_float(q.w & 0xffff0000u)}; }
              { const u32x4 q = ck; k[0] = (f32x2){__uint_as_float(q.x << 16), __uint_as_float(q.x & 0xffff0000u)}; k[1] = (f32x2){__uint_as_float(q.y << 16), __uint_as_float(q.y & 0xffff0000u)};
                k[2] = (f32x2){__uint_as_float(q.z << 16), __uint_as_float(q.z & 0xffff0000u)}; k[3] = (f32x2){__uint_as_float(q.w << 16), __uint_as_float(q.w & 0xffff0000u)}; }
              f32x2 offb[4], totC[4];
#pragma unroll
              for (int j = 0; j < 4; ++j) { offb[j] = (f32x2){0.f, 0.f}; totC[j] = (f32x2){0.f, 0.f}; }
#pragma unroll
              for (int b = 0; b < 4; ++b) { const f32x4 x0 = *(const LAS f32x4*)(BT + b * 64 + c8), x1 = *(const LAS f32x4*)(BT + b * 64 + c8 + 4);
                  const f32x2 y[4] = {{x0[0], x0[1]}, {x0[2], x0[3]}, {x1[0], x1[1]}, {x1[2], x1[3]}};
                  const float fb = b < blk ? 1.0f : 0.0f;
#pragma unroll
                  for (int j = 0; j < 4; ++j) { totC[j] += y[j]; offb[j] += y[j] * fb; } }
              f32x2 ckk[4], cka[4], crk[4];
              { const f32x4 a0 = *(const LAS f32x4*)(HC + c8), a1 = *(const LAS f32x4*)(HC + c8 + 4), b0 = *(const LAS f32x4*)(HC + 64 + c8), b1 = *(const LAS f32x4*)(HC + 64 + c8 + 4), c0 = *(const LAS f32x4*)(HC + 128 + c8), c1 = *(const LAS f32x4*)(HC + 128 + c8 + 4);
                ckk[0] = (f32x2){a0[0], a0[1]}; ckk[1] = (f32x2){a0[2], a0[3]}; ckk[2] = (f32x2){a1[0], a1[1]}; ckk[3] = (f32x2){a1[2], a1[3]};
                cka[0] = (f32x2){b0[0], b0[1]}; cka[1] = (f32x2){b0[2], b0[3]}; cka[2] = (f32x2){b1[0], b1[1]}; cka[3] = (f32x2){b1[2], b1[3]};
                crk[0] = (f32x2){c0[0], c0[1]}; crk[1] = (f32x2){c0[2], c0[3]}; crk[2] = (f32x2){c1[0], c1[1]}; crk[3] = (f32x2){c1[2], c1[3]}; }
              f32x2 kk[4], s2 = (f32x2){0.f, 0.f};
#pragma unroll
              for (int j = 0; j < 4; ++j) { kk[j] = k[j] * ckk[j]; s2 += kk[j] * kk[j]; }
              float ss = s2.x + s2.y;
              ss += SHX(ss, 1); ss += SHX(ss, 2); ss += SHX(ss, 4);
              const float rn = 1.0f / sqrtf(fmaxf(ss, 1e-24f));
              f32x2 alv[4], csv[4], csm[4];
              { const f32x4 a0 = *(const LAS f32x4*)(AL + tau * LD32 + c8), a1 = *(const LAS f32x4*)(AL + tau * LD32 + c8 + 4), c0 = *(const LAS f32x4*)(LW + tau * LD32 + c8), c1 = *(const LAS f32x4*)(LW + tau * LD32 + c8 + 4);
                const int tm = (tau & 15) ? tau - 1 : tau; f32x4 e0 = *(const LAS f32x4*)(LW + tm * LD32 + c8), e1 = *(const LAS f32x4*)(LW + tm * LD32 + c8 + 4);
                if ((tau & 15) == 0) { e0 = F4Z; e1 = F4Z; }
                alv[0] = (f32x2){a0[0], a0[1]}; alv[1] = (f32x2){a0[2], a0[3]}; alv[2] = (f32x2){a1[0], a1[1]}; alv[3] = (f32x2){a1[2], a1[3]};
                csv[0] = (f32x2){c0[0], c0[1]} + offb[0]; csv[1] = (f32x2){c0[2], c0[3]} + offb[1]; csv[2] = (f32x2){c1[0], c1[1]} + offb[2]; csv[3] = (f32x2){c1[2], c1[3]} + offb[3];
                csm[0] = (f32x2){e0[0], e0[1]} + offb[0]; csm[1] = (f32x2){e0[2], e0[3]} + offb[1]; csm[2] = (f32x2){e1[0], e1[1]} + offb[2]; csm[3] = (f32x2){e1[2], e1[3]} + offb[3]; }
              f32x2 at[4], rt[4], bt[4], kt[4], bh[4], kh[4], bon2 = (f32x2){0.f, 0.f};
#pragma unroll
              for (int j = 0; j < 4; ++j) { const f32x2 al = alv[j], cs = csv[j], dh = totC[j] - cs;
                  const f32x2 kkn = kk[j] * rn, kd = k[j] * ((al - 1.0f) * cka[j] + 1.0f), bb = kkn * al;
                  bon2 += r[j] * kd * crk[j];
                  const f32x2 encs = (f32x2){__builtin_amdgcn_exp2f(-cs.x), __builtin_amdgcn_exp2f(-cs.y)}, eh = (f32x2){__builtin_amdgcn_exp2f(dh.x), __builtin_amdgcn_exp2f(dh.y)};
                  const f32x2 ecm = (f32x2){__builtin_amdgcn_exp2f(csm[j].x), __builtin_amdgcn_exp2f(csm[j].y)}, ecs = (f32x2){__builtin_amdgcn_exp2f(cs.x), __builtin_amdgcn_exp2f(cs.y)};
                  at[j] = -(ecm * kkn); rt[j] = ecs * r[j]; bt[j] = encs * bb; kt[j] = encs * kd; bh[j] = eh * bb; kh[j] = eh * kd; }
              if (tau == 63) {
#pragma unroll
                  for (int j = 0; j < 4; ++j) { gC[c8 + 2 * j] = __builtin_amdgcn_exp2f(totC[j].x); gC[c8 + 2 * j + 1] = __builtin_amdgcn_exp2f(totC[j].y); } }
#define PK8V(a) ((u32x4){pk2(a[0].x, a[0].y), pk2(a[1].x, a[1].y), pk2(a[2].x, a[2].y), pk2(a[3].x, a[3].y)})
              *(LAS u32x4*)(SLOT(0) + tau * LD16 + c8) = PK8V(at); *(LAS u32x4*)(SLOT(1) + tau * LD16 + c8) = PK8V(rt);
              *(LAS u32x4*)(SLOT(2) + tau * LD16 + c8) = PK8V(bt); *(LAS u32x4*)(SLOT(3) + tau * LD16 + c8) = PK8V(kt);
              *(LAS u32x4*)(SLOT(4) + tau * LD16 + c8) = PK8V(bh); *(LAS u32x4*)(SLOT(9) + tau * LD16 + c8) = PK8V(kh);
#undef PK8V
              *(LAS u32x4*)(SLOT(10) + tau * LD16 + c8) = cv;
              if (d == 0) *(u32x4*)(GATE + (size_t)row * DA + 64 * h + c8) = *(const LAS u32x4*)(SLOT(11) + pos * LD16 + c8);
              float bon = bon2.x + bon2.y;
              bon += SHX(bon, 1); bon += SHX(bon, 2); bon += SHX(bon, 4);
              BONUS[((size_t)d * M + row) * NH + h] = bon; }
            LBAR();
            }
            { int nitem = d == 0 ? item : item + G; const int nd = d ^ 1; if (nitem >= (M / 64) * NH) nitem = item; CA_ISSUE(nitem, nd); }
            for (int repB = 0; repB < (PROBE_SUB == 2 ? 2 : 1); ++repB) {
            { STG; bf16x8 aB[2], aA[2], aK[2];
#pragma unroll
              for (int ks = 0; ks < 2; ++ks) { aB[ks] = frag_rm(SLOT(2), m0, ks, fr, fq); aA[ks] = frag_rm(SLOT(0), m0, ks, fr, fq); aK[ks] = frag_rm(SLOT(3), m0, ks, fr, fq); }
#pragma unroll
              for (int nn = 0; nn < 2; ++nn) { const int n0 = 16 * (np + nn), n = n0 + fr; bf16x8 bA[2], bB[2], bK[2], bR[2];
#pragma unroll
                  for (int ks = 0; ks < 2; ++ks) { bA[ks] = frag_rm(SLOT(0), n0, ks, fr, fq); bB[ks] = frag_rm(SLOT(2), n0, ks, fr, fq); bK[ks] = frag_rm(SLOT(3), n0, ks, fr, fq); bR[ks] = frag_rm(SLOT(1), n0, ks, fr, fq); }
                  f32x4 p0 = mm2(aB, bA, F4Z), p1 = mm2(aA, bB, F4Z), p2 = mm2(aA, bK, F4Z), p3 = mm2(aB, bR, F4Z), p4 = mm2(aK, bR, F4Z), t0;
#pragma unroll
                  for (int r = 0; r < 4; ++r) { const int m = m0 + 4 * fq + r;
                      p0[r] = m < n ? p0[r] : 0.f; p1[r] = n < m ? p1[r] : 0.f; p2[r] = n < m ? p2[r] : 0.f; p3[r] = m <= n ? p3[r] : 0.f; p4[r] = m <= n ? p4[r] : 0.f;
                      t0[r] = p1[r] + (m == n ? 1.0f : 0.f); }
                  st_nat(SLOT(5), n0, m0, fr, fq, p0); st_nat(SLOT(6), n0, m0, fr, fq, p1); st_nat(SLOT(7), n0, m0, fr, fq, t0);
                  st_nat(SLOT(8), n0, m0, fr, fq, p2); st_nat(SLOT(11), n0, m0, fr, fq, p3); st_nat(SLOT(12), n0, m0, fr, fq, p4); } }
            LBAR();
#define MM1(a, b, c) __builtin_amdgcn_mfma_f32_16x16x32_bf16(a, b, c, 0, 0, 0)
            { STG; const int b = wave >> 2, bm0 = 32 * b + 16 * ((wave >> 1) & 1), bn0 = 32 * b + 16 * (wave & 1), oc = 32 * (1 - b) - 32 * b;
              const bf16x8 aT = frag_rm(SLOT(5), bm0, b, fr, fq), aR = frag_rm(SLOT(6), bm0, b, fr, fq), bR = frag_rm(SLOT(6), bn0, b, fr, fq), bT = frag_rm(SLOT(5), bn0, b, fr, fq);
              st_nat(SLOT(2), bn0, bm0, fr, fq, MM1(aT, bR, F4Z)); st_nat(SLOT(2), bn0, bm0 + oc, fr, fq, MM1(aR, bT, F4Z)); }
            LBAR();
#pragma unroll
            for (int kq = 1; kq <= 4; ++kq) {
                STG; const int b = wave >> 2, bm0 = 32 * b + 16 * ((wave >> 1) & 1), bn0 = 32 * b + 16 * (wave & 1), oc = 32 * (1 - b) - 32 * b;
                const int pin = (kq & 1) ? 2 : 3, pout = (kq & 1) ? 3 : 2, tin = (kq & 1) ? 7 : 13, tout = (kq & 1) ? 13 : 7;
                const bf16x8 aPT = frag_rm(SLOT(pin), bm0, 1 - b, fr, fq), bTn = frag_rm(SLOT(tin), bn0, b, fr, fq);
                st_nat(SLOT(tout), bn0, bm0, fr, fq, MM1(aPT, bTn, ld4bf(SLOT(tin) + (bn0 + fr) * LD16 + bm0 + 4 * fq)));
                if (kq < 4) { const bf16x8 aPR = frag_rm(SLOT(pin), bm0, b, fr, fq), bPR = frag_rm(SLOT(pin), bn0, b, fr, fq), bPT = frag_rm(SLOT(pin), bn0, 1 - b, fr, fq);
                    st_nat(SLOT(pout), bn0, bm0, fr, fq, MM1(aPT, bPR, F4Z));
                    st_nat(SLOT(pout), bn0, bm0 + oc, fr, fq, MM1(aPR, bPT, F4Z)); }
                LBAR();
            }
            { STG; if (wave < 4) { const int xm0 = 16 * ((wave >> 1) & 1), xn0 = 32 + 16 * (wave & 1);
                  const bf16x8 a = frag_rm(SLOT(6), xm0, 1, fr, fq), bb = frag_tr(SLOT(7), 32, xn0, fr, fq);
                  st_nat(SLOT(13), xn0, xm0, fr, fq, MM1(a, bb, F4Z)); } }
            LBAR();
            { STG; if (wave < 4) { const int tn0 = 32 + 16 * ((wave >> 1) & 1), tm0 = 16 * (wave & 1);
                  const bf16x8 a = frag_rm(SLOT(13), tn0, 0, fr, fq), bb = frag_rm(SLOT(7), tm0, 0, fr, fq);
                  st_nat(SLOT(7), tm0, tn0, fr, fq, MM1(a, bb, F4Z)); } }
            LBAR();
#undef MM1
            { STG; const int xt = wave, n0 = 16 * (xt & 3); bf16x8 b[2];
              if (xt < 4) { b[0] = frag_rm(SLOT(11), n0, 0, fr, fq); b[1] = frag_rm(SLOT(11), n0, 1, fr, fq); }
              else { b[0] = frag_tr(SLOT(4), 0, n0, fr, fq); b[1] = frag_tr(SLOT(4), 32, n0, fr, fq); }
#pragma unroll
              for (int mm = 0; mm < 4; ++mm) { bf16x8 a[2] = {frag_rm(SLOT(7), 16 * mm, 0, fr, fq), frag_rm(SLOT(7), 16 * mm, 1, fr, fq)};
                  st_nat(xt < 4 ? SLOT(5) : SLOT(6), n0, 16 * mm, fr, fq, mm2(a, b, F4Z)); } }
            LBAR();
            }
            for (int repC = 0; repC < (PROBE_SUB == 3 ? 2 : 1); ++repC) {
            { STG; bf16x8 aAt[2] = {frag_tr(SLOT(0), 0, m0, fr, fq), frag_tr(SLOT(0), 32, m0, fr, fq)}, aAk[2] = {frag_rm(SLOT(8), m0, 0, fr, fq), frag_rm(SLOT(8), m0, 1, fr, fq)};
              bf16* pyt = (bf16*)(F.ws + WS_PYT) + qi * 4096; bf16* qyt = (bf16*)(F.ws + WS_QYT) + qi * 4096; bf16* pst = (bf16*)(F.ws + WS_PST) + qi * 4096;
#pragma unroll
              for (int nn = 0; nn < 2; ++nn) { const int n0 = 16 * (np + nn), n = n0 + fr, mb = m0 + 4 * fq;
                  bf16x8 bRb[2] = {frag_rm(SLOT(5), n0, 0, fr, fq), frag_rm(SLOT(5), n0, 1, fr, fq)}, bBh[2] = {frag_rm(SLOT(6), n0, 0, fr, fq), frag_rm(SLOT(6), n0, 1, fr, fq)};
                  const f32x4 py = mm2(aAt, bRb, ld4bf(SLOT(1) + n * LD16 + mb)), qy = mm2(aAk, bRb, ld4bf(SLOT(12) + n * LD16 + mb));
                  f32x4 psi, qsi;
#pragma unroll
                  for (int r = 0; r < 4; ++r) { psi[r] = (mb + r == n) ? gC[n] : 0.f; qsi[r] = bf2f(SLOT(9)[(mb + r) * LD16 + n]); }
                  const f32x4 ps = mm2(aAt, bBh, psi), qs = mm2(aAk, bBh, qsi);
                  { const int fo = fm_off(n0, m0, fr, fq); *(u32x2*)(pyt + fo) = pk4(py); *(u32x2*)(qyt + fo) = pk4(qy); *(u32x2*)(pst + fo) = pk4(ps); }
                  st_nat(SLOT(2), n0, m0, fr, fq, qs); } }
            LBAR();
            { STG; bf16* nct = (bf16*)(F.ws + WS_NCT) + qi * 4096;
              bf16x8 a[2] = {frag_rm(SLOT(2), m0, 0, fr, fq), frag_rm(SLOT(2), m0, 1, fr, fq)};
#pragma unroll
              for (int nn = 0; nn < 2; ++nn) { const int n0 = 16 * (np + nn); bf16x8 b[2] = {frag_tr(SLOT(10), 0, n0, fr, fq), frag_tr(SLOT(10), 32, n0, fr, fq)};
                  *(u32x2*)(nct + ((((n0 >> 4) * 4 + mt) * 64 + lane) << 2)) = pk4(mm2(a, b, F4Z));
                  } }
            LBAR();
            }
        }
    }
#undef STG
#undef CA_ISSUE
}

__device__ __forceinline__ void p_chunkB(Frame& F, int l) {
    PH_LOCALS(F); PH_LAYER(l);
    const int fr = lane & 15, fq = lane >> 4;
    LAS bf16* Sl = (LAS bf16*)(F.lds + wave * 2304);
    const bf16* PST = (const bf16*)(F.ws + WS_PST); const bf16* NCT = (const bf16*)(F.ws + WS_NCT); bf16* SC = (bf16*)(F.ws + WS_SC);
    for (int cp = bx; cp < 64; cp += G) {
        const int cslot = wave >> 2, chain = 2 * cp + cslot, vb = wave & 3, b = chain >> 5, h = (chain >> 1) & 15, d = chain & 1, cb = 64 + b * 64; constexpr int NC = 64;
        LAS bf16* AL = (LAS bf16*)(F.lds + 20480) + cslot * 3 * 4096;
        f32x4 S[4];
        { const float* src = F.in[I_STATE] + ((((size_t)b * NL + l) * 2 + d) * NH + h) * 4096 + (size_t)(16 * vb + fr) * 64 + 4 * fq;
#pragma unroll
          for (int T = 0; T < 4; ++T) S[T] = *(const f32x4*)(src + 16 * T); }
        bf16x8 Aq[8][2]; u32x2 Nq[8][4];
#define LB_QI(step) ((((size_t)(cb + (d ? NC - 1 - (step) : (step)))) * 16 + h) * 2 + d)
#define LB_LDA(u, step) do { const int st_ = (step) < NC ? (step) : NC - 1; const bf16* ps_ = PST + LB_QI(st_) * 4096 + vb * 1024 + lane * 8; Aq[u][0] = *(const bf16x8*)ps_; Aq[u][1] = *(const bf16x8*)(ps_ + 512); } while (0)
#define LB_LDN(u, step) do { const int st_ = (step) < NC ? (step) : NC - 1; const bf16* nc_ = NCT + LB_QI(st_) * 4096 + ((vb * 4 * 64 + lane) << 2); \
        _Pragma("unroll") for (int mt_ = 0; mt_ < 4; ++mt_) Nq[u][mt_] = *(const u32x2*)(nc_ + mt_ * 256); } while (0)
#pragma unroll
        for (int u = 0; u < 8; ++u) { LB_LDA(u, u); LB_LDN(u, u); }
        *(LAS bf16x8*)(AL + ((vb * 2 + 0) * 64 + lane) * 8) = Aq[0][0]; *(LAS bf16x8*)(AL + ((vb * 2 + 1) * 64 + lane) * 8) = Aq[0][1];
        LB_LDA(0, 8);
        for (int g = 0; g < NC; g += 8) {
#pragma unroll
            for (int u = 0; u < 8; ++u) {
                const int step = g + u; const size_t q = LB_QI(step); bf16* scg = SC + q * 4096;
#pragma unroll
                for (int T = 0; T < 4; ++T) { const u32x2 w = pk4(S[T]); *(LAS u32x2*)(Sl + fr * LD16 + 16 * T + 4 * fq) = w; *(u32x2*)(scg + fm_off(16 * vb, 16 * T, fr, fq)) = w; }
                { LAS bf16* nb_ = AL + ((step + 1) % 3) * 4096; const int u1 = (u + 1) & 7;
                  *(LAS bf16x8*)(nb_ + ((vb * 2 + 0) * 64 + lane) * 8) = Aq[u1][0]; *(LAS bf16x8*)(nb_ + ((vb * 2 + 1) * 64 + lane) * 8) = Aq[u1][1];
                  LB_LDA(u1, step + 9); }
                LBAR();
                const LAS bf16* cbuf = AL + (step % 3) * 4096 + lane * 8;
                const bf16x8 b0 = *(const LAS bf16x8*)(Sl + fr * LD16 + 8 * fq), b1 = *(const LAS bf16x8*)(Sl + fr * LD16 + 8 * fq + 32);
#pragma unroll
                for (int mt = 0; mt < 4; ++mt) { const u32x2 nw = Nq[u][mt];
                    f32x4 acc = (f32x4){__uint_as_float(nw.x << 16), __uint_as_float(nw.x & 0xffff0000u), __uint_as_float(nw.y << 16), __uint_as_float(nw.y & 0xffff0000u)};
                    acc = __builtin_amdgcn_mfma_f32_16x16x32_bf16(*(const LAS bf16x8*)(cbuf + (mt * 2) * 512), b0, acc, 0, 0, 0);
                    acc = __builtin_amdgcn_mfma_f32_16x16x32_bf16(*(const LAS bf16x8*)(cbuf + (mt * 2 + 1) * 512), b1, acc, 0, 0, 0);
                    S[mt] = acc; }
                LB_LDN(u, step + 8);
            }
        }
#undef LB_LDA
#undef LB_LDN
#undef LB_QI
        LBAR();
    }
    const int w0 = (G > 64) ? (bx - 64) * NWAVES + wave : bx * NWAVES + wave, wst = (G > 64) ? (G - 64) * NWAVES : G * NWAVES;
    if (G > 64 && bx < 64) return;
    for (int t = w0; t < 2048; t += wst) {
        const int chain = t >> 2, vb = t & 3, b = chain >> 5, h = (chain >> 1) & 15, d = chain & 1, cb = b * 4; constexpr int NC = 4;
        f32x4 S[4];
#pragma unroll
        for (int T = 0; T < 4; ++T) S[T] = (f32x4){0.f, 0.f, 0.f, 0.f};
        bf16x8 Apf[4][8]; u32x2 Npf[4][4];
#define CB_QI(step) ((((size_t)(cb + (d ? NC - 1 - (step) : (step)))) * 16 + h) * 2 + d)
#define CB_LOAD(u, step) do { const size_t q_ = CB_QI(step); const bf16* ps_ = PST + q_ * 4096 + lane * 8; const bf16* nc_ = NCT + q_ * 4096 + ((vb * 4 * 64 + lane) << 2); \
        _Pragma("unroll") for (int mt_ = 0; mt_ < 4; ++mt_) { Apf[u][2 * mt_] = *(const bf16x8*)(ps_ + mt_ * 1024); Apf[u][2 * mt_ + 1] = *(const bf16x8*)(ps_ + mt_ * 1024 + 512); Npf[u][mt_] = *(const u32x2*)(nc_ + mt_ * 256); } } while (0)
        CB_LOAD(0, 0); CB_LOAD(1, 1); CB_LOAD(2, 2); CB_LOAD(3, 3);
#pragma unroll
        for (int u = 0; u < 4; ++u) {
            const int step = u; const size_t q = CB_QI(step); bf16* scg = SC + q * 4096;
            asm volatile("" ::: "memory");
#pragma unroll
            for (int T = 0; T < 4; ++T) { const u32x2 w = pk4(S[T]); *(LAS u32x2*)(Sl + fr * LD16 + 16 * T + 4 * fq) = w; *(u32x2*)(scg + fm_off(16 * vb, 16 * T, fr, fq)) = w; }
            asm volatile("s_waitcnt lgkmcnt(0)" ::: "memory");
            const bf16x8 b0 = *(const LAS bf16x8*)(Sl + fr * LD16 + 8 * fq), b1 = *(const LAS bf16x8*)(Sl + fr * LD16 + 8 * fq + 32);
#pragma unroll
            for (int mt = 0; mt < 4; ++mt) { const u32x2 nw = Npf[u][mt];
                f32x4 acc = (f32x4){__uint_as_float(nw.x << 16), __uint_as_float(nw.x & 0xffff0000u), __uint_as_float(nw.y << 16), __uint_as_float(nw.y & 0xffff0000u)};
                acc = __builtin_amdgcn_mfma_f32_16x16x32_bf16(Apf[u][2 * mt], b0, acc, 0, 0, 0);
                acc = __builtin_amdgcn_mfma_f32_16x16x32_bf16(Apf[u][2 * mt + 1], b1, acc, 0, 0, 0);
                S[mt] = acc; }
            asm volatile("s_waitcnt lgkmcnt(0)" ::: "memory");
        }
#undef CB_LOAD
#undef CB_QI
        { float* dst = F.out + (size_t)M * D + ((((size_t)b * NL + l) * 2 + d) * NH + h) * 4096 + (size_t)(16 * vb + fr) * 64 + 4 * fq;
#pragma unroll
          for (int T = 0; T < 4; ++T) *(f32x4*)(dst + 16 * T) = S[T]; }
    }
}

__device__ __forceinline__ void p_chunkC(Frame& F, int l) {
    PH_LOCALS(F); PH_LAYER(l);
    LAS unsigned char* lds = F.lds;
    const int fr = lane & 15, fq = lane >> 4, d = wave >> 2, nb = wave & 3;
    const bf16* PS = (const bf16*)(F.ws + WS_PS); const bf16* GATE = (const bf16*)(F.ws + WS_GATE); const float* BONUS = (const float*)(F.ws + WS_BONUS);
    bf16* O = (bf16*)(F.ws + WS_O);
    constexpr int NIT = (M / 64) * NH;
    f32x4 gnw[4], gnb[4]; int hcur = -1;
    bf16x8 fa0[4][2], fb0[4]; u32x4 pv0, pg0; float pb00, pb01;
    LAS bf16* VT0 = (LAS bf16*)(lds + 2 * 17408);
#define CC_ISSUE(item_, fa, fb, pv, pg, pb0, pb1) do { const int ci_ = (item_) >> 4, h_ = (item_) & 15; const size_t qi_ = ((size_t)ci_ * 16 + h_) * 2 + d; \
        const bf16* sc_ = (const bf16*)(F.ws + WS_SC) + qi_ * 4096 + lane * 8; \
        const bf16* py_ = (const bf16*)(F.ws + WS_PYT) + qi_ * 4096 + nb * 1024 + lane * 8; const bf16* qy_ = (const bf16*)(F.ws + WS_QYT) + qi_ * 4096 + nb * 1024 + lane * 8; \
        fb[0] = *(const bf16x8*)py_; fb[1] = *(const bf16x8*)(py_ + 512); fb[2] = *(const bf16x8*)qy_; fb[3] = *(const bf16x8*)(qy_ + 512); \
        _Pragma("unroll") for (int vt4_ = 0; vt4_ < 4; ++vt4_) { fa[vt4_][0] = *(const bf16x8*)(sc_ + vt4_ * 1024); fa[vt4_][1] = *(const bf16x8*)(sc_ + vt4_ * 1024 + 512); } \
        const int row_ = ci_ * 64 + (tid >> 3), chn_ = 64 * h_ + (tid & 7) * 8; \
        pv = *(const u32x4*)(PS + (size_t)row_ * CSH + 2 * DA + chn_); pg = *(const u32x4*)(GATE + (size_t)row_ * DA + chn_); pb0 = BONUS[(size_t)row_ * NH + h_]; pb1 = BONUS[((size_t)M + row_) * NH + h_]; } while (0)
#define CC_BODY(item_, fa, fb, pv, pg, pb0, pb1, next_) do { const int ci = (item_) >> 4, h = (item_) & 15, R0 = ci * 64; \
        if (h != hcur) { hcur = h; _Pragma("unroll") for (int vtile = 0; vtile < 4; ++vtile) { gnw[vtile] = *(const f32x4*)(F.in[I_GNW] + (size_t)l * DA + 64 * h + 16 * vtile + 4 * fq); gnb[vtile] = *(const f32x4*)(F.in[I_GNB] + (size_t)l * DA + 64 * h + 16 * vtile + 4 * fq); } } \
        const u32x4 cv = pv, cgt = pg; const float bon = pb0 + pb1; \
        { const int p_ = tid >> 3, c_ = (tid & 7) * 8; *(LAS u32x4*)(VT0 + p_ * LD16 + c_) = cv; *(LAS u32x4*)(VT0 + (64 + 63 - p_) * LD16 + c_) = cv; } \
        LBAR(); \
        f32x4 acc[4]; float s = 0.f; \
        _Pragma("unroll") for (int vtile = 0; vtile < 4; ++vtile) { f32x4 a = F4Z; \
            a = __builtin_amdgcn_mfma_f32_16x16x32_bf16(fa[vtile][0], fb[0], a, 0, 0, 0); a = __builtin_amdgcn_mfma_f32_16x16x32_bf16(fa[vtile][1], fb[1], a, 0, 0, 0); \
            a = __builtin_amdgcn_mfma_f32_16x16x32_bf16(frag_tr(VT0 + d * 64 * LD16, 0, 16 * vtile, fr, fq), fb[2], a, 0, 0, 0); a = __builtin_amdgcn_mfma_f32_16x16x32_bf16(frag_tr(VT0 + d * 64 * LD16, 32, 16 * vtile, fr, fq), fb[3], a, 0, 0, 0); \
            acc[vtile] = a; s += (a[0] + a[1]) + (a[2] + a[3]); } \
        if ((next_) < NIT) CC_ISSUE((next_), fa, fb, pv, pg, pb0, pb1); \
        s += SHX(s, 16); s += SHX(s, 32); \
        const float mean = s * (1.0f / 64.0f); float qv = 0.f; \
        _Pragma("unroll") for (int vtile = 0; vtile < 4; ++vtile) { acc[vtile] = acc[vtile] - mean; const f32x4 a = acc[vtile]; qv += (a[0] * a[0] + a[1] * a[1]) + (a[2] * a[2] + a[3] * a[3]); } \
        qv += SHX(qv, 16); qv += SHX(qv, 32); \
        const float rstd = 1.0f / sqrtf(qv * (1.0f / 64.0f) + GN_EPS); \
        const int tau = 16 * nb + fr, pos = d ? 63 - tau : tau; \
        LAS float* Yd = (LAS float*)(lds + d * 17408); \
        _Pragma("unroll") for (int vtile = 0; vtile < 4; ++vtile) { const int v0 = 16 * vtile + 4 * fq; \
            *(LAS f32x4*)(Yd + pos * LD32 + v0) = acc[vtile] * rstd * gnw[vtile] + gnb[vtile]; } \
        LBAR(); \
        { const int pos2 = tid >> 3, c8 = (tid & 7) * 8, row = R0 + pos2, chn = 64 * h + c8; \
          const LAS float* Y0 = (const LAS float*)lds; const LAS float* Y1 = (const LAS float*)(lds + 17408); \
          float v[8], gt[8], o[8]; unpack8(cv, v); unpack8(cgt, gt); \
          const f32x4 y00 = *(const LAS f32x4*)(Y0 + pos2 * LD32 + c8), y01 = *(const LAS f32x4*)(Y0 + pos2 * LD32 + c8 + 4), y10 = *(const LAS f32x4*)(Y1 + pos2 * LD32 + c8), y11 = *(const LAS f32x4*)(Y1 + pos2 * LD32 + c8 + 4); \
          _Pragma("unroll") for (int j = 0; j < 4; ++j) { o[j] = (y00[j] + y10[j] + bon * v[j]) * gt[j]; o[4 + j] = (y01[j] + y11[j] + bon * v[4 + j]) * gt[4 + j]; } \
          *(u32x4*)(O + (size_t)row * D + chn) = pack8(o); } \
        LBAR(); } while (0)
    if (bx < NIT) CC_ISSUE(bx, fa0, fb0, pv0, pg0, pb00, pb01);
    for (int item = bx; item < NIT; item += G) {
        CC_BODY(item, fa0, fb0, pv0, pg0, pb00, pb01, item + G);
    }
#undef CC_BODY
#undef CC_ISSUE
}

__device__ __forceinline__ void p_final(Frame& F) {
    PH_LOCALS(F);
    const int gw = bx * NWAVES + wave, NGW = G * NWAVES;
    const float* fg = F.in[I_FNG]; const bf16* X = (const bf16*)(F.ws + WS_X);
    f32x4 fgv[8];
#pragma unroll
    for (int j = 0; j < 8; ++j) fgv[j] = *(const f32x4*)(fg + 8 * lane + 512 * (j >> 1) + 4 * (j & 1));
    for (int row = gw; row < M; row += NGW) {
        const bf16* xr = X + (size_t)row * D; float* orow = F.out + (size_t)row * D;
        float v[4][8]; float ss = 0.f;
#pragma unroll
        for (int j = 0; j < 4; ++j) { unpack8(*(const u32x4*)(xr + 8 * lane + 512 * j), v[j]);
#pragma unroll
            for (int e = 0; e < 8; ++e) ss += v[j][e] * v[j][e]; }
        WAVE_SUM(ss); const float rstd = 1.0f / sqrtf(ss * (1.0f / D) + RMS_EPS);
#pragma unroll
        for (int j = 0; j < 4; ++j) { const int c = 8 * lane + 512 * j;
            *(f32x4*)(orow + c) = (f32x4){v[j][0], v[j][1], v[j][2], v[j][3]} * rstd * fgv[2 * j];
            *(f32x4*)(orow + c + 4) = (f32x4){v[j][4], v[j][5], v[j][6], v[j][7]} * rstd * fgv[2 * j + 1]; }
    }
}

constexpr int PH_PER_LAYER = 10, N_PHASES = 2 + NL * PH_PER_LAYER;
__global__ void __launch_bounds__(NWAVES * 64, 2) hymba_fwd(Args args) {
    extern __shared__ __attribute__((aligned(16))) unsigned char lds[];
    Frame F;
    F.lds = (LAS unsigned char*)lds;
    F.tid = threadIdx.x; F.lane = F.tid & 63; F.wave = __builtin_amdgcn_readfirstlane(F.tid >> 6);
    F.G = gridDim.x; F.bx = blockIdx.x;
    F.in = args.in; F.out = args.out; F.ws = args.ws;
    for (int u = F.tid; u < (LDS_BYTES - LDSCTL_OFF) / 4; u += NWAVES * 64) ((LAS unsigned*)(F.lds + LDSCTL_OFF))[u] = 0u;
    __syncthreads();
    volatile LAS unsigned* MISC = (volatile LAS unsigned*)(F.lds + MISC_OFF);
    unsigned* barw = (unsigned*)(F.ws + WS_CTL) + CW_BAR;
    XcdBarrier bar; bar.bar = barw; bar.x = 0; bar.st = nullptr;
    if (MK_N_LAUNCHES == 1) bar = xcd_barrier_post(barw, MISC + 8);
    const int lo = args.ph_lo, hi = args.ph_hi;
#define IN(k) (lo <= (k) && (k) < hi)
#define SEAM(k) do { if (MK_N_LAUNCHES == 1 && IN(k) && IN((k) + 1)) xcd_barrier(bar); } while (0)

    for (int rep = 0; rep < ((PROBE_DUP == 30) ? 2 : 1); ++rep)
    if (IN(0)) { p0_prologue(F); __syncthreads(); } SEAM(0);
    bf16* H = (bf16*)(F.ws + WS_H); bf16* O = (bf16*)(F.ws + WS_O); bf16* P = (bf16*)(F.ws + WS_P); bf16* HID = (bf16*)(F.ws + WS_HID);
    const float* mod = (const float*)(F.ws + WS_MOD);
    for (int l = 0; l < NL; ++l) {
        const int pb = 1 + l * PH_PER_LAYER;
        const float* xlo = F.in[I_XP]; const float* xhi = F.in[I_XS]; bf16* XS = (bf16*)(F.ws + WS_X);
        float* dummy = (float*)(F.ws + WS_P);
        for (int rep = 0; rep < ((PROBE_DUP == 7) ? 2 : 1); ++rep)
        if (IN(pb + 0)) { p_adaln(F, l, 0, xlo, xhi, l == 0 ? nullptr : XS); } SEAM(pb + 0);
        for (int rep = 0; rep < ((PROBE_DUP == 1 || PROBE_DUP == 20) ? 2 : 1); ++rep)
        if (IN(pb + 1)) { pg8::Gemm g{H, (const bf16*)(F.ws + WS_WIN + l * SZ_WIN), M, PINP, D}; pg8::StaticOrder S; { int cb_ = F.bx, cg_ = F.G; asm volatile("" : "+s"(cb_), "+s"(cg_)); S.init(M, PINP, cg_, cb_, D); }
            EpiP E{P, PINP, CSH}; pg8::gemm_phase<EpiP, pg8::StaticOrder, true, true>(F.lds, g, S, E, F.wave); } SEAM(pb + 1);
        for (int rep = 0; rep < ((PROBE_DUP == 2) ? 2 : 1); ++rep)
        if (IN(pb + 2)) { p_shift(F, l); } SEAM(pb + 2);
        if (IN(pb + 3)) { for (int rep = 0; rep < ((PROBE_DUP == 3) ? 2 : 1); ++rep) p_chunkA(F, l); } SEAM(pb + 3);
        for (int rep = 0; rep < ((PROBE_DUP == 4) ? 2 : 1); ++rep)
        if (IN(pb + 4)) { p_chunkB(F, l);
            for (int rep = 0; rep < ((PROBE_DUP == 13) ? 2 : 1); ++rep) p_gmlp(F, l, F.G > 64 ? (F.bx >= 64 ? F.bx - 64 : -1) : F.bx, F.G > 64 ? F.G - 64 : F.G); } SEAM(pb + 4);
        for (int rep = 0; rep < ((PROBE_DUP == 5) ? 2 : 1); ++rep)
        if (IN(pb + 5)) { p_chunkC(F, l); } SEAM(pb + 5);
        if ((PROBE_DUP == 6 || PROBE_DUP == 20) && IN(pb + 6)) { pg8::Gemm g{O, (const bf16*)(F.ws + WS_WOUT + l * SZ_WOUT), M, D, D}; pg8::StaticOrder S; { int cb_ = F.bx, cg_ = F.G; asm volatile("" : "+s"(cb_), "+s"(cg_)); S.init(M, D, cg_, cb_, D); }
            EpiRes E{xlo, xhi, l == 0 ? nullptr : XS, (bf16*)dummy, mod + (size_t)l * 5 * MODW, 2 * D}; pg8::gemm_phase<EpiRes, pg8::StaticOrder, true, true>(F.lds, g, S, E, F.wave); }
        if (IN(pb + 6)) { pg8::Gemm g{O, (const bf16*)(F.ws + WS_WOUT + l * SZ_WOUT), M, D, D}; pg8::FullRoundsOrder S; pg8::TailHalfOrder S2; { int cb_ = F.bx, cg_ = F.G; asm volatile("" : "+s"(cb_), "+s"(cg_)); S.init(M, D, cg_, cb_, D); S2.init(M, D, cg_, cb_, D); }
            EpiRes E{xlo, xhi, l == 0 ? nullptr : XS, XS, mod + (size_t)l * 5 * MODW, 2 * D}; pg8::gemm_phase<EpiRes, pg8::FullRoundsOrder, true, true>(F.lds, g, S, E, F.wave);
            pg8::gemm_phase<EpiRes, pg8::TailHalfOrder, true, true, true>(F.lds, g, S2, E, F.wave); } SEAM(pb + 6);
        for (int rep = 0; rep < ((PROBE_DUP == 7) ? 2 : 1); ++rep)
        if (IN(pb + 7)) { p_adaln(F, l, 1, xlo, xhi, XS); } SEAM(pb + 7);
        for (int rep = 0; rep < ((PROBE_DUP == 8 || PROBE_DUP == 20) ? 2 : 1); ++rep)
        if (IN(pb + 8)) { pg8::Gemm g{H, (const bf16*)(F.ws + WS_WGU + l * SZ_WGU), M, NGU, D}; pg8::StaticOrder S; { int cb_ = F.bx, cg_ = F.G; asm volatile("" : "+s"(cb_), "+s"(cg_)); S.init(M, NGU, cg_, cb_, D); }
            EpiSwi E{HID, DFF}; pg8::gemm_phase<EpiSwi, pg8::StaticOrder, true, true>(F.lds, g, S, E, F.wave); } SEAM(pb + 8);
        if ((PROBE_DUP == 9 || PROBE_DUP == 20) && IN(pb + 9)) { pg8::Gemm g{HID, (const bf16*)(F.ws + WS_WD + l * SZ_WD), M, D, DFF}; pg8::StaticOrder S; { int cb_ = F.bx, cg_ = F.G; asm volatile("" : "+s"(cb_), "+s"(cg_)); S.init(M, D, cg_, cb_, DFF); }
            EpiRes E{xlo, xhi, XS, (bf16*)dummy, mod + (size_t)l * 5 * MODW, 5 * D}; pg8::gemm_phase<EpiRes, pg8::StaticOrder, true, true>(F.lds, g, S, E, F.wave); }
        if (IN(pb + 9)) { pg8::Gemm g{HID, (const bf16*)(F.ws + WS_WD + l * SZ_WD), M, D, DFF}; pg8::FullRoundsOrder S; pg8::TailHalfOrder S2; { int cb_ = F.bx, cg_ = F.G; asm volatile("" : "+s"(cb_), "+s"(cg_)); S.init(M, D, cg_, cb_, DFF); S2.init(M, D, cg_, cb_, DFF); }
            EpiRes E{xlo, xhi, XS, XS, mod + (size_t)l * 5 * MODW, 5 * D}; pg8::gemm_phase<EpiRes, pg8::FullRoundsOrder, true, true>(F.lds, g, S, E, F.wave);
            pg8::gemm_phase<EpiRes, pg8::TailHalfOrder, true, true, true>(F.lds, g, S2, E, F.wave); } SEAM(pb + 9);
    }
    if (IN(N_PHASES - 1)) { p_final(F); }
#undef IN
#undef SEAM
}

extern "C" void kernel_launch(void* const* d_in, const int* in_sizes, int n_in, void* d_out, int out_size, void* d_ws, size_t ws_size, hipStream_t stream) {
    static int grid = 0;
    if (grid == 0) {
        if (n_in != 30 || ws_size < WS_END) { fprintf(stderr, "kernel_launch: need 30 inputs and >= %zu bytes of workspace; got n_in %d, ws %zu\n", (size_t)WS_END, n_in, ws_size); grid = -1; return; }
        int dev = 0, cus = 0, per_cu = 0;
        if (hipGetDevice(&dev) != hipSuccess || hipDeviceGetAttribute(&cus, hipDeviceAttributeMultiprocessorCount, dev) != hipSuccess) { grid = -1; return; }
        if (hipFuncSetAttribute((const void*)hymba_fwd, hipFuncAttributeMaxDynamicSharedMemorySize, LDS_BYTES) != hipSuccess) { fprintf(stderr, "kernel_launch: hipFuncSetAttribute failed\n"); grid = -1; return; }
        if (hipOccupancyMaxActiveBlocksPerMultiprocessor(&per_cu, (const void*)hymba_fwd, NWAVES * 64, LDS_BYTES) != hipSuccess || per_cu < 1)
            fprintf(stderr, "kernel_launch: note: occupancy query reports %d workgroups per CU\n", per_cu);
        (void)hipGetLastError();
        grid = cus;
    }
    if (grid < 0) return;
    if (hipMemsetAsync((char*)d_ws + WS_CTL, 0, CTL_ZERO_BYTES, stream) != hipSuccess) return;
    Args a{};
    for (int i = 0; i < 30; ++i) a.in[i] = (const float*)d_in[i];
    a.out = (float*)d_out; a.ws = (unsigned char*)d_ws; a.pad = 0;
    if (MK_N_LAUNCHES == 1) {
        a.ph_lo = 0; a.ph_hi = N_PHASES; a.li = 0;
        hipLaunchKernelGGL(hymba_fwd, dim3(grid), dim3(NWAVES * 64), LDS_BYTES, stream, a);
    } else {
        for (int k = 0; k < N_PHASES; ++k) { a.ph_lo = k; a.ph_hi = k + 1; a.li = k;
            hipLaunchKernelGGL(hymba_fwd, dim3(grid), dim3(NWAVES * 64), LDS_BYTES, stream, a); }
    }
}
```

Measured before the change: 10.30 ms.

## Tune epilogue vectorization, weight transposes, shift scan, chunk masking and fast math

Bundles several independent changes. It switches the residual epilogue to a permuted layout with 16-byte loads and stores. It widens the weight-transpose tiles to 64 columns with a swizzled LDS layout and nontemporal loads, and packs LoRA weights eight at a time into a fragment-friendly layout. It also restructures the token-shift pass with double-buffered loads, skips MFMAs for fully masked tiles in the intra-chunk products, and preloads head-fixed biases and gate weights when the grid size divides by 16. Faster exp2-based GELU and hardware rsq replace slower math, trading a little precision for fewer instructions.

```diff
diff --git a/kernel.hip b/kernel.hip
--- a/kernel.hip
+++ b/kernel.hip
@@ -249,7 +249,8 @@
 __device__ __forceinline__ u32x4 pack8(const float (&f)[8]) { u32x4 o; o.x = pk2(f[0], f[1]); o.y = pk2(f[2], f[3]); o.z = pk2(f[4], f[5]); o.w = pk2(f[6], f[7]); return o; }
 __device__ __forceinline__ float fsigmoid(float x) { return __builtin_amdgcn_rcpf(1.0f + __expf(-x)); }
 __device__ __forceinline__ float ftanh(float x) { return 1.0f - 2.0f * __builtin_amdgcn_rcpf(1.0f + __expf(2.0f * x)); }
-__device__ __forceinline__ float gelu_tanh(float x) { const float u = 1.5957691216057308f * (x + 0.044715f * x * x * x); return x * __builtin_amdgcn_rcpf(1.0f + __expf(-u)); }
+__device__ __forceinline__ float gelu_tanh(float x) {
+    constexpr float c1 = -1.5957691216057308f * 1.4426950408889634f, c2 = c1 * 0.044715f; const float p = __builtin_fmaf(x * x, c2, c1); return x * __builtin_amdgcn_rcpf(1.0f + __builtin_amdgcn_exp2f(x * p)); }
 __device__ __forceinline__ int hw_lane() { int l; asm volatile("v_mbcnt_lo_u32_b32 %0, -1, 0\n\tv_mbcnt_hi_u32_b32 %0, -1, %0" : "=v"(l)); return l; }
 #define SHX(v, X) __int_as_float(__builtin_amdgcn_ds_bpermute((lane ^ (X)) << 2, __float_as_int(v)))
 #define WAVE_SUM(v) do { v += SHX(v, 1); v += SHX(v, 2); v += SHX(v, 4); v += SHX(v, 8); v += SHX(v, 16); v += SHX(v, 32); } while (0)
@@ -357,7 +358,7 @@
     }
 };
 struct EpiRes {
-    static constexpr bool PERM = false, AFTER_DRAIN = false;
+    static constexpr bool PERM = true, AFTER_DRAIN = false;
     const float* xlo; const float* xhi; const bf16* xb_in; bf16* xb_out; const float* modl; int goff;
     __device__ __forceinline__ void operator()(const f32x4 (&acc)[2][2][4][2], const pg8::Unit& u, int wr, int wc, int fr, int fq) const {
         const int pm = u.pm; const int midx = pm < 16 ? 0 : 1 + ((pm - 16) >> 4);
@@ -367,30 +368,32 @@
         const bf16* bbase = xb_in + (size_t)pm * 256 * D;
         bf16* ob = xb_out + (size_t)pm * 256 * D;
         const bool half = u.bh >= 0;
-        const int col0 = u.pn * 256 + (u.bh > 0 ? 128 : 0) + wc * 32 + 4 * fq;
+        const int col0 = u.pn * 256 + (u.bh > 0 ? 128 : 0) + wc * 32 + 8 * fq;
         f32x4 gvv[2][2];
 #pragma unroll
         for (int bj = 0; bj < 2; ++bj)
 #pragma unroll
-            for (int n = 0; n < 2; ++n) gvv[bj][n] = (bj == 1 && half) ? (f32x4){0.f, 0.f, 0.f, 0.f} : *(const f32x4*)(gv + col0 + bj * 128 + n * 16);
+            for (int n = 0; n < 2; ++n) gvv[bj][n] = (bj == 1 && half) ? (f32x4){0.f, 0.f, 0.f, 0.f} : *(const f32x4*)(gv + col0 + bj * 128 + n * 4);
         const size_t rbase = (size_t)(wr * 64 + fr) * D + col0;
         u32x4 xr[8][2][2];
 #define ER_LOAD(g_) do { const size_t off_ = rbase + (size_t)(((g_) >> 2) * 128 + ((g_) & 3) * 16) * D; \
-            _Pragma("unroll") for (int bj = 0; bj < 2; ++bj) { if (bj == 1 && half) continue; _Pragma("unroll") for (int n = 0; n < 2; ++n) { \
-                if (f32in) xr[g_][bj][n] = *(const u32x4*)(base + off_ + bj * 128 + n * 16); \
-                else { const u32x2 t_ = *(const u32x2*)(bbase + off_ + bj * 128 + n * 16); xr[g_][bj][n].x = t_.x; xr[g_][bj][n].y = t_.y; } } } } while (0)
+            _Pragma("unroll") for (int bj = 0; bj < 2; ++bj) { if (bj == 1 && half) continue; \
+                if (f32in) { xr[g_][bj][0] = *(const u32x4*)(base + off_ + bj * 128); xr[g_][bj][1] = *(const u32x4*)(base + off_ + bj * 128 + 4); } \
+                else xr[g_][bj][0] = *(const u32x4*)(bbase + off_ + bj * 128); } } while (0)
         ER_LOAD(0); ER_LOAD(1); ER_LOAD(2);
         asm volatile("" ::: "memory");
 #pragma unroll
         for (int g = 0; g < 8; ++g) { const int ai = g >> 2, m = g & 3; const size_t off = rbase + (size_t)(ai * 128 + m * 16) * D;
 #pragma unroll
             for (int bj = 0; bj < 2; ++bj) { if (bj == 1 && half) continue;
-#pragma unroll
-                for (int n = 0; n < 2; ++n) { const u32x4 r = xr[g][bj][n];
-                    const f32x4 xo = f32in ? (f32x4){__uint_as_float(r.x), __uint_as_float(r.y), __uint_as_float(r.z), __uint_as_float(r.w)}
-                                           : (f32x4){__uint_as_float(r.x << 16), __uint_as_float(r.x & 0xffff0000u), __uint_as_float(r.y << 16), __uint_as_float(r.y & 0xffff0000u)};
-                    const f32x4 xn = xo + gvv[bj][n] * acc[ai][bj][m][n];
-                    u32x2 w; w.x = pg8::cvt_pk_bf16(xn[0], xn[1]); w.y = pg8::cvt_pk_bf16(xn[2], xn[3]); *(u32x2*)(ob + off + bj * 128 + n * 16) = w; } }
+                const u32x4 r0 = xr[g][bj][0], r1 = xr[g][bj][1];
+                const f32x4 xo0 = f32in ? (f32x4){__uint_as_float(r0.x), __uint_as_float(r0.y), __uint_as_float(r0.z), __uint_as_float(r0.w)}
+                                        : (f32x4){__uint_as_float(r0.x << 16), __uint_as_float(r0.x & 0xffff0000u), __uint_as_float(r0.y << 16), __uint_as_float(r0.y & 0xffff0000u)};
+                const f32x4 xo1 = f32in ? (f32x4){__uint_as_float(r1.x), __uint_as_float(r1.y), __uint_as_float(r1.z), __uint_as_float(r1.w)}
+                                        : (f32x4){__uint_as_float(r0.z << 16), __uint_as_float(r0.z & 0xffff0000u), __uint_as_float(r0.w << 16), __uint_as_float(r0.w & 0xffff0000u)};
+                const f32x4 xn0 = xo0 + gvv[bj][0] * acc[ai][bj][m][0], xn1 = xo1 + gvv[bj][1] * acc[ai][bj][m][1];
+                u32x4 w; w.x = pg8::cvt_pk_bf16(xn0[0], xn0[1]); w.y = pg8::cvt_pk_bf16(xn0[2], xn0[3]); w.z = pg8::cvt_pk_bf16(xn1[0], xn1[1]); w.w = pg8::cvt_pk_bf16(xn1[2], xn1[3]);
+                *(u32x4*)(ob + off + bj * 128) = w; }
             asm volatile("" ::: "memory");
             if (g + 3 < 8) { ER_LOAD(g + 3); }
             asm volatile("" ::: "memory"); }
@@ -418,24 +421,29 @@
 
 template <int MAP>
 __device__ __forceinline__ void tr_item(const float* W, int K, int N, bf16* WT, LAS float* scr, int item, int lane) {
-    const int nblk = N / 32, kb = item / nblk, nb = item % nblk, k0 = 64 * kb, n0 = 32 * nb;
-#pragma unroll 8
-    for (int i = 0; i < 32; ++i) { const int kk = 2 * i + (lane >> 5); scr[kk * 33 + (lane & 31)] = W[(size_t)(k0 + kk) * N + n0 + (lane & 31)]; }
+    const int nblk = (N + 63) >> 6, kb = item / nblk, nb = item - kb * nblk, k0 = 64 * kb, n0 = 64 * nb;
+    const int lr = lane >> 4, lc = 4 * (lane & 15); const bool okc = n0 + lc < N;
+    f32x4 v[16];
+#pragma unroll
+    for (int i = 0; i < 16; ++i) v[i] = okc ? __builtin_nontemporal_load((const f32x4*)(W + (size_t)(k0 + 4 * i + lr) * N + n0 + lc)) : (f32x4){0.f, 0.f, 0.f, 0.f};
+#pragma unroll
+    for (int i = 0; i < 16; ++i) { const int kk = 4 * i + lr; *(LAS f32x4*)(scr + kk * 64 + (lc ^ (8 * (kk >> 3)))) = v[i]; }
     LDS_WAIT(); asm volatile("" ::: "memory");
     const int c = lane & 7;
 #pragma unroll
-    for (int j = 0; j < 4; ++j) { const int n = (lane >> 3) + 8 * j; const LAS float* s = scr + (8 * c) * 33 + n;
-        u32x4 o; o.x = pk2(s[0 * 33], s[1 * 33]); o.y = pk2(s[2 * 33], s[3 * 33]); o.z = pk2(s[4 * 33], s[5 * 33]); o.w = pk2(s[6 * 33], s[7 * 33]);
+    for (int i = 0; i < 8; ++i) { const int n = (lane >> 3) + 8 * i; const LAS float* sp = scr + (8 * c) * 64 + (n ^ (8 * c));
+        u32x4 o; o.x = pk2(sp[0 * 64], sp[1 * 64]); o.y = pk2(sp[2 * 64], sp[3 * 64]); o.z = pk2(sp[4 * 64], sp[5 * 64]); o.w = pk2(sp[6 * 64], sp[7 * 64]);
         const int nn = n0 + n; const int orow = MAP == 0 ? nn : (256 * (nn >> 7) + (nn & 127) + (MAP == 2 ? 128 : 0));
-        *(u32x4*)(WT + (size_t)orow * K + k0 + 8 * c) = o; }
+        if (nn < N) *(u32x4*)(WT + (size_t)orow * K + k0 + 8 * c) = o; }
     LDS_WAIT(); asm volatile("" ::: "memory");
 }
 __device__ __forceinline__ void p0_prologue(Frame& F) {
     PH_LOCALS(F);
     LAS float* scr = (LAS float*)(F.lds + wave * 16384);
     const int gw = bx * NWAVES + wave, NGW = G * NWAVES;
-    constexpr int I_IN = (D / 64) * (PIN / 32), I_OUT = (D / 64) * (D / 32), I_GU = (D / 64) * (DFF / 32), I_DN = (DFF / 64) * (D / 32);
+    constexpr int I_IN = (D / 64) * ((PIN + 63) / 64), I_OUT = (D / 64) * (D / 64), I_GU = (D / 64) * (DFF / 64), I_DN = (DFF / 64) * (D / 64);
     constexpr int PL = I_IN + I_OUT + 2 * I_GU + I_DN;
+    for (int repc = 0; repc < (PROBE_DUP == 31 ? 4 : 1); ++repc)
     for (int it = gw; it < NL * PL; it += NGW) {
         const int l = it / PL; int r = it % PL;
         if (r < I_IN) { tr_item<0>(F.in[I_WIN] + (size_t)l * D * PIN, D, PIN, (bf16*)(F.ws + WS_WIN + l * SZ_WIN), scr, r, lane); continue; } r -= I_IN;
@@ -448,10 +456,15 @@
     { constexpr int PADV = (PINP - PIN) * D * 2 / 16;
       for (int i = gt; i < NL * PADV; i += NGT) { const int l = i / PADV, r = i % PADV; ((u32x4*)(F.ws + WS_WIN + l * SZ_WIN + (size_t)PIN * D * 2))[r] = (u32x4){0u, 0u, 0u, 0u}; } }
     { bf16* w2t = (bf16*)(F.ws + WS_W2T); bf16* a2t = (bf16*)(F.ws + WS_A2T); bf16* g2t = (bf16*)(F.ws + WS_G2T); bf16* wsp = (bf16*)(F.ws + WS_WSP);
-      for (int i = gt; i < NL * 2 * 1024 * 64; i += NGT) { const int k = i & 63, n = (i >> 6) & 1023, ld = i >> 16;
-          w2t[i] = (bf16)f2bf(F.in[I_W2][((size_t)ld * 64 + k) * 1024 + n]); a2t[i] = (bf16)f2bf(F.in[I_A2][((size_t)ld * 64 + k) * 1024 + n]); }
-      for (int i = gt; i < NL * 1024 * 160; i += NGT) { const int k = i % 160, n = (i / 160) & 1023, l = i / (160 * 1024);
-          g2t[i] = (bf16)f2bf(F.in[I_G2][((size_t)l * 160 + k) * 1024 + n]); }
+      for (int i = gt; i < NL * 2 * 8 * 1024; i += NGT) { const int n = i & 1023, kg = (i >> 10) & 7, ld = i >> 13; float w[8], a[8];
+#pragma unroll
+          for (int j = 0; j < 8; ++j) { const size_t o = ((size_t)ld * 64 + 8 * kg + j) * 1024 + n; w[j] = F.in[I_W2][o]; a[j] = F.in[I_A2][o]; }
+          const size_t fo = ((((size_t)ld * 64 + (n >> 4)) * 2 + (kg >> 2)) * 64 + 16 * (kg & 3) + (n & 15)) * 8;
+          *(u32x4*)(w2t + fo) = pack8(w); *(u32x4*)(a2t + fo) = pack8(a); }
+      for (int i = gt; i < NL * 20 * 1024; i += NGT) { const int n = i & 1023, kg = (i >> 10) % 20, l = (i >> 10) / 20; float g[8];
+#pragma unroll
+          for (int j = 0; j < 8; ++j) g[j] = F.in[I_G2][((size_t)l * 160 + 8 * kg + j) * 1024 + n];
+          *(u32x4*)(g2t + ((size_t)l * 1024 + n) * 160 + 8 * kg) = pack8(g); }
       for (int i = gt; i < NL * 8 * 128 * 128; i += NGT) wsp[i] = (bf16)f2bf(F.in[I_WSP][i]); }
     __syncthreads();
     { LAS float* sv = (LAS float*)F.lds;
@@ -460,6 +473,7 @@
       __syncthreads();
       float* mod = (float*)(F.ws + WS_MOD);
       const int c4 = tid & 15, kg = tid >> 4;
+      for (int repm = 0; repm < (PROBE_DUP == 32 ? 4 : 1); ++repm)
       for (int item = bx; item < NL * (MODW / 64); item += G) {
           const int l = item / (MODW / 64), n0 = (item % (MODW / 64)) * 64;
           const float* W = F.in[I_WMOD] + (size_t)l * D * MODW + n0 + 4 * c4;
@@ -507,7 +521,7 @@
             { const int nr = row + 1 < rend ? row + 1 : row; const float* xr = AL_ROWPTR(nr);
 #pragma unroll
               for (int j = 0; j < 8; ++j) nx[j] = *(const f32x4*)(xr + 4 * lane + 256 * j); }
-            WAVE_SUM(ss); const float rstd = 1.0f / sqrtf(ss * (1.0f / D) + RMS_EPS);
+            WAVE_SUM(ss); const float rstd = __builtin_amdgcn_rsqf(ss * (1.0f / D) + RMS_EPS);
 #pragma unroll
             for (int j = 0; j < 8; ++j) { const int c = 4 * lane + 256 * j;
                 const f32x4 o = v[j] * rstd * ca[j] + cb[j];
@@ -533,7 +547,7 @@
             { const int nr = row + 1 < rend ? row + 1 : row; const bf16* xr = xb + (size_t)nr * D;
 #pragma unroll
               for (int j = 0; j < 4; ++j) nx[j] = *(const u32x4*)(xr + 8 * lane + 512 * j); }
-            WAVE_SUM(ss); const float rstd = 1.0f / sqrtf(ss * (1.0f / D) + RMS_EPS);
+            WAVE_SUM(ss); const float rstd = __builtin_amdgcn_rsqf(ss * (1.0f / D) + RMS_EPS);
 #pragma unroll
             for (int j = 0; j < 4; ++j) { float o[8];
 #pragma unroll
@@ -573,73 +587,111 @@
     const bf16* P = (const bf16*)(F.ws + WS_P); bf16* PS = (bf16*)(F.ws + WS_PS); bf16* LORA = (bf16*)(F.ws + WS_LORA);
     const float* mu = F.in[I_MU] + (size_t)l * 4 * CSH;
     constexpr int CG = CSH / 8;
-    if (tid >= CG) return;
-    const int col = tid * 8; const int act = (col >= 3 * DA && col < 3 * DA + LW) ? 1 : (col >= 3 * DA + LW + LAA ? 2 : 0);
-    f32x2 m[4][4];
-#pragma unroll
-    for (int q = 0; q < 4; ++q) { const f32x4 a = *(const f32x4*)(mu + q * CSH + col), b = *(const f32x4*)(mu + q * CSH + col + 4); m[q][0] = (f32x2){a[0], a[1]}; m[q][1] = (f32x2){a[2], a[3]}; m[q][2] = (f32x2){b[0], b[1]}; m[q][3] = (f32x2){b[2], b[3]}; }
 #define SH_UNPK(q_, v_) do { v_[0] = (f32x2){__uint_as_float((q_).x << 16), __uint_as_float((q_).x & 0xffff0000u)}; v_[1] = (f32x2){__uint_as_float((q_).y << 16), __uint_as_float((q_).y & 0xffff0000u)}; \
         v_[2] = (f32x2){__uint_as_float((q_).z << 16), __uint_as_float((q_).z & 0xffff0000u)}; v_[3] = (f32x2){__uint_as_float((q_).w << 16), __uint_as_float((q_).w & 0xffff0000u)}; } while (0)
-#define SH_STORE(row_, a_) do { float o_[8] = {a_[0].x, a_[0].y, a_[1].x, a_[1].y, a_[2].x, a_[2].y, a_[3].x, a_[3].y}; \
-        if (act == 1) { _Pragma("unroll") for (int jx = 0; jx < 8; ++jx) o_[jx] = ftanh(o_[jx]); } else if (act == 2) { _Pragma("unroll") for (int jx = 0; jx < 8; ++jx) o_[jx] = fsigmoid(o_[jx]); } \
-        if (col >= 3 * DA) { const int cgl = (col - 3 * DA) >> 3; *(u32x4*)(LORA + ((((size_t)((row_) >> 4) * 9 + (cgl >> 2)) * 64 + 16 * (cgl & 3) + ((row_) & 15)) << 3)) = pack8(o_); } \
-        else *(u32x4*)(PS + (size_t)(row_) * CSH + col) = pack8(o_); } while (0)
+#define SH_LDMU(col_, m_, c0_, four_) do { _Pragma("unroll") for (int q = 0; q < 4; ++q) { const f32x4 a_ = *(const f32x4*)(mu + q * CSH + (col_)), b_ = *(const f32x4*)(mu + q * CSH + (col_) + 4); \
+            m_[q][0] = (f32x2){a_[0], a_[1]}; m_[q][1] = (f32x2){a_[2], a_[3]}; m_[q][2] = (f32x2){b_[0], b_[1]}; m_[q][3] = (f32x2){b_[2], b_[3]}; } \
+        _Pragma("unroll") for (int e = 0; e < 4; ++e) c0_[e] = (f32x2){1.f, 1.f} - ((four_) ? ((m_[0][e] + m_[1][e]) + (m_[2][e] + m_[3][e])) : (m_[0][e] + m_[1][e])); } while (0)
     const u32x4 Z4 = (u32x4){0u, 0u, 0u, 0u};
-    { f32x2 c0[4];
-#pragma unroll
-      for (int e = 0; e < 4; ++e) c0[e] = (f32x2){1.f, 1.f} - ((m[0][e] + m[1][e]) + (m[2][e] + m[3][e]));
-      for (int u = bx; u < 256; u += G) {
-          const int gc = u & 63; const bf16* pc = P + ((size_t)MCTX + (size_t)(u >> 6) * 4096 + gc) * PINP + col;
-          const int rowb = MCTX + (u >> 6) * 4096 + gc;
-          u32x4 up = Z4, cur = *(const u32x4*)pc;
-          for (int g0 = 0; g0 < 64; g0 += 4) {
-              u32x4 dn[4], lf[4], rt[4];
-#pragma unroll
-              for (int i = 0; i < 4; ++i) { const int gr = g0 + i; const bf16* pr = pc + (size_t)gr * 64 * PINP;
-                  dn[i] = gr < 63 ? *(const u32x4*)(pr + (size_t)64 * PINP) : Z4; lf[i] = gc > 0 ? *(const u32x4*)(pr - PINP) : Z4; rt[i] = gc < 63 ? *(const u32x4*)(pr + PINP) : Z4; }
-#pragma unroll
-              for (int i = 0; i < 4; ++i) { f32x2 g[4], a[4], nb[4]; SH_UNPK(cur, g);
-#pragma unroll
-                  for (int e = 0; e < 4; ++e) a[e] = c0[e] * g[e];
-                  SH_UNPK(lf[i], nb);
-#pragma unroll
-                  for (int e = 0; e < 4; ++e) a[e] += m[0][e] * nb[e];
-                  SH_UNPK(rt[i], nb);
-#pragma unroll
-                  for (int e = 0; e < 4; ++e) a[e] += m[1][e] * nb[e];
-                  SH_UNPK(up, nb);
+    for (int u0 = bx; u0 < 256; u0 += G) {
+        const int u = G == 256 ? ((u0 & 7) >> 1) * 64 + 32 * (u0 & 1) + (u0 >> 3) : u0;
+        const int gr = u & 63, rowb = MCTX + (u >> 6) * 4096 + gr * 64;
+        const bf16* pu_ = P + (size_t)rowb * PINP;
+        { u32x4 dn[2][4], lf[2][4], rt[2][4], ru[2], rc[2]; f32x2 m[4][4], c0[4], up[4], cur[4];
+#define SJ_COL(it_) (8 * ((((3 * wave + ((it_) >> 2)) >> 2) * 64) + lane))
+#define SJ_G0(it_) (16 * ((3 * wave + ((it_) >> 2)) & 3) + 4 * ((it_) & 3))
+#define SJ_LOAD(it_, b_) do { const int g_ = SJ_G0(it_); const bf16* pr0_ = pu_ + (size_t)g_ * PINP + SJ_COL(it_); \
+            _Pragma("unroll") for (int i = 0; i < 4; ++i) { const int gc = g_ + i; const bf16* pr = pr0_ + (size_t)i * PINP; \
+                dn[b_][i] = gc < 63 ? *(const u32x4*)(pr + PINP) : Z4; lf[b_][i] = gr > 0 ? *(const u32x4*)(pr - (size_t)64 * PINP) : Z4; rt[b_][i] = gr < 63 ? *(const u32x4*)(pr + (size_t)64 * PINP) : Z4; } \
+            if (((it_) & 3) == 0) { ru[b_] = g_ > 0 ? *(const u32x4*)(pr0_ - PINP) : Z4; rc[b_] = *(const u32x4*)pr0_; } } while (0)
+          SJ_LOAD(0, 0);
+#pragma unroll
+          for (int it = 0; it < 12; ++it) { const int b = it & 1, col = SJ_COL(it), g0 = SJ_G0(it);
+              if (it + 1 < 12) SJ_LOAD(it + 1, (it + 1) & 1);
+              if ((it & 3) == 0) { SH_LDMU(col, m, c0, true); SH_UNPK(ru[b], up); SH_UNPK(rc[b], cur); }
+#pragma unroll
+              for (int i = 0; i < 4; ++i) { f32x2 a[4], nb[4], dv[4];
+#pragma unroll
+                  for (int e = 0; e < 4; ++e) a[e] = c0[e] * cur[e] + m[0][e] * up[e];
+                  SH_UNPK(lf[b][i], nb);
 #pragma unroll
                   for (int e = 0; e < 4; ++e) a[e] += m[2][e] * nb[e];
-                  SH_UNPK(dn[i], nb);
+                  SH_UNPK(rt[b][i], nb);
 #pragma unroll
                   for (int e = 0; e < 4; ++e) a[e] += m[3][e] * nb[e];
-                  const int row = rowb + (g0 + i) * 64; SH_STORE(row, a);
-                  up = cur; cur = dn[i]; }
-          }
-      } }
-    { f32x2 c0[4];
-#pragma unroll
-      for (int e = 0; e < 4; ++e) c0[e] = (f32x2){1.f, 1.f} - (m[0][e] + m[1][e]);
+                  SH_UNPK(dn[b][i], dv);
+#pragma unroll
+                  for (int e = 0; e < 4; ++e) a[e] += m[1][e] * dv[e];
+                  const int row = rowb + g0 + i;
+                  *(u32x4*)(PS + (size_t)row * CSH + col) = (u32x4){pk2(a[0].x, a[0].y), pk2(a[1].x, a[1].y), pk2(a[2].x, a[2].y), pk2(a[3].x, a[3].y)};
+#pragma unroll
+                  for (int e = 0; e < 4; ++e) { up[e] = cur[e]; cur[e] = dv[e]; } } }
+#undef SJ_LOAD
+#undef SJ_G0
+#undef SJ_COL
+        }
+        if (tid < 504) {
+            const int rs = tid / 36, lg = tid - rs * 36, col = 3 * DA + 8 * lg; const int act = lg < LW / 8 ? 1 : (lg >= (LW + LAA) / 8 ? 2 : 0);
+            f32x2 m[4][4], c0[4]; SH_LDMU(col, m, c0, true);
+            u32x4 q5[5][5];
+#define SL_LOAD(k_, b_) do { const int gc_ = rs + 14 * (k_) < 64 ? rs + 14 * (k_) : 63; const bf16* pr = pu_ + (size_t)gc_ * PINP + col; \
+            q5[b_][0] = *(const u32x4*)pr; q5[b_][1] = gc_ > 0 ? *(const u32x4*)(pr - PINP) : Z4; q5[b_][2] = gc_ < 63 ? *(const u32x4*)(pr + PINP) : Z4; \
+            q5[b_][3] = gr > 0 ? *(const u32x4*)(pr - (size_t)64 * PINP) : Z4; q5[b_][4] = gr < 63 ? *(const u32x4*)(pr + (size_t)64 * PINP) : Z4; } while (0)
+            SL_LOAD(0, 0); SL_LOAD(1, 1); SL_LOAD(2, 2); SL_LOAD(3, 3); SL_LOAD(4, 4);
+#pragma unroll
+            for (int k = 0; k < 5; ++k) { const int gcx = rs + 14 * k, b = k;
+                f32x2 a[4], nb[4];
+                SH_UNPK(q5[b][0], nb);
+#pragma unroll
+                for (int e = 0; e < 4; ++e) a[e] = c0[e] * nb[e];
+#pragma unroll
+                for (int q = 0; q < 4; ++q) { SH_UNPK(q5[b][1 + q], nb);
+#pragma unroll
+                    for (int e = 0; e < 4; ++e) a[e] += m[q][e] * nb[e]; }
+                float o_[8] = {a[0].x, a[0].y, a[1].x, a[1].y, a[2].x, a[2].y, a[3].x, a[3].y};
+                if (act == 1) {
+#pragma unroll
+                    for (int jx = 0; jx < 8; ++jx) o_[jx] = ftanh(o_[jx]); }
+                else if (act == 2) {
+#pragma unroll
+                    for (int jx = 0; jx < 8; ++jx) o_[jx] = fsigmoid(o_[jx]); }
+                const int row = rowb + gcx;
+                if (gcx < 64) *(u32x4*)(LORA + ((((size_t)(row >> 4) * 9 + (lg >> 2)) * 64 + 16 * (lg & 3) + (row & 15)) << 3)) = pack8(o_); }
+#undef SL_LOAD
+        }
+    }
+    if (tid >= CG) return;
+    { const int col = tid * 8; const int act = (col >= 3 * DA && col < 3 * DA + LW) ? 1 : (col >= 3 * DA + LW + LAA ? 2 : 0);
+      f32x2 m[4][4], c0[4]; SH_LDMU(col, m, c0, false);
       const int rpw = (MCTX + G - 1) / G, rbeg = bx * rpw, rend = rbeg + rpw < MCTX ? rbeg + rpw : MCTX;
-      if (rbeg < rend) {
-          const bf16* pc = P + (size_t)rbeg * PINP + col;
-          u32x4 prev = (rbeg & 255) ? *(const u32x4*)(pc - PINP) : Z4, cur = *(const u32x4*)pc;
-          for (int row = rbeg; row < rend; ++row) { const bf16* pr = P + (size_t)row * PINP + col;
-              const u32x4 nxt = (row & 255) != 255 ? *(const u32x4*)(pr + PINP) : Z4;
-              f32x2 g[4], a[4], nb[4]; SH_UNPK(cur, g);
-#pragma unroll
-              for (int e = 0; e < 4; ++e) a[e] = c0[e] * g[e];
-              SH_UNPK(prev, nb);
-#pragma unroll
-              for (int e = 0; e < 4; ++e) a[e] += m[0][e] * nb[e];
-              SH_UNPK(nxt, nb);
-#pragma unroll
-              for (int e = 0; e < 4; ++e) a[e] += m[1][e] * nb[e];
-              SH_STORE(row, a);
-              prev = (row & 255) != 255 ? cur : Z4; cur = ((row & 255) != 255 || row + 1 >= rend) ? nxt : *(const u32x4*)(pr + PINP); }
+      for (int r0 = rbeg; r0 < rend; r0 += 8) {
+          u32x4 raw[10];
+#pragma unroll
+          for (int i = 0; i < 10; ++i) { int r = r0 - 1 + i; r = r < 0 ? 0 : (r > MCTX - 1 ? MCTX - 1 : r); raw[i] = *(const u32x4*)(P + (size_t)r * PINP + col); }
+#pragma unroll
+          for (int i = 0; i < 8; ++i) { const int row = r0 + i; f32x2 a[4], nb[4];
+              SH_UNPK(raw[i + 1], nb);
+#pragma unroll
+              for (int e = 0; e < 4; ++e) a[e] = c0[e] * nb[e];
+              if ((row & 255) != 0) { SH_UNPK(raw[i], nb);
+#pragma unroll
+                  for (int e = 0; e < 4; ++e) a[e] += m[0][e] * nb[e]; }
+              if ((row & 255) != 255) { SH_UNPK(raw[i + 2], nb);
+#pragma unroll
+                  for (int e = 0; e < 4; ++e) a[e] += m[1][e] * nb[e]; }
+              float o_[8] = {a[0].x, a[0].y, a[1].x, a[1].y, a[2].x, a[2].y, a[3].x, a[3].y};
+              if (act == 1) {
+#pragma unroll
+                  for (int jx = 0; jx < 8; ++jx) o_[jx] = ftanh(o_[jx]); }
+              else if (act == 2) {
+#pragma unroll
+                  for (int jx = 0; jx < 8; ++jx) o_[jx] = fsigmoid(o_[jx]); }
+              if (row < rend) {
+                  if (col >= 3 * DA) { const int cgl = (col - 3 * DA) >> 3; *(u32x4*)(LORA + ((((size_t)(row >> 4) * 9 + (cgl >> 2)) * 64 + 16 * (cgl & 3) + (row & 15)) << 3)) = pack8(o_); }
+                  else *(u32x4*)(PS + (size_t)row * CSH + col) = pack8(o_); } }
       } }
 #undef SH_UNPK
-#undef SH_STORE
+#undef SH_LDMU
 }
 
 #define F4Z ((f32x4){0.f, 0.f, 0.f, 0.f})
@@ -693,7 +745,7 @@
 #pragma unroll
           for (int i = 0; i < 32; ++i) { v[i] -= mean; qq += v[i] * v[i]; }
           qq += SHX(qq, 1); qq += SHX(qq, 2);
-          const float rstd = 1.0f / sqrtf(qq * (1.0f / 128.0f) + LN_EPS);
+          const float rstd = __builtin_amdgcn_rsqf(qq * (1.0f / 128.0f) + LN_EPS);
 #pragma unroll
           for (int i = 0; i < 4; ++i) { float o[8]; const f32x4 g0 = lgv[2 * i], g1 = lgv[2 * i + 1], b0 = lbv[2 * i], b1 = lbv[2 * i + 1];
 #pragma unroll
@@ -747,7 +799,7 @@
     acc = __builtin_amdgcn_mfma_f32_16x16x32_bf16(a[0], b[0], acc, 0, 0, 0); return __builtin_amdgcn_mfma_f32_16x16x32_bf16(a[1], b[1], acc, 0, 0, 0); }
 __device__ __forceinline__ bf16x8 as_frag(const u32x4 q) { return __builtin_bit_cast(bf16x8, q); }
 
-__device__ __forceinline__ void p_chunkA(Frame& F, int l) {
+__device__ __forceinline__ void p_chunkA(Frame& F, int l, const bool fixh) {
     PH_LOCALS(F); PH_LAYER(l);
     LAS unsigned char* lds = F.lds;
     const int lane0 = lane, lane00 = lane;
@@ -763,14 +815,24 @@
     u32x4 pf_w[2], pf_a[2], pf_g[5], pf_r, pf_k, pf_v; bf16x8 Bg[2][5], Bw[2][2], Ba[2][2]; float biw[2], bia[2];
 #define CA_ISSUE(item_, d_) do { const int ci_ = (item_) >> 4, h_ = (item_) & 15, R0_ = ci_ * 64; int lane0 = lane00; asm volatile("" : "+v"(lane0)); \
         const bf16* arow_ = (const bf16*)(F.ws + WS_LORA) + ((((size_t)(R0_ >> 4) + (wave >> 1)) * 9 * 64 + lane0) << 3); \
-        pf_w[0] = *(const u32x4*)arow_; pf_w[1] = *(const u32x4*)(arow_ + 512); pf_a[0] = *(const u32x4*)(arow_ + 1024); pf_a[1] = *(const u32x4*)(arow_ + 1536); \
-        if ((d_) == 0) { _Pragma("unroll") for (int ks_ = 0; ks_ < 5; ++ks_) { pf_g[ks_] = *(const u32x4*)(arow_ + 2048 + 512 * ks_); \
-            _Pragma("unroll") for (int nn_ = 0; nn_ < 2; ++nn_) Bg[nn_][ks_] = *(const bf16x8*)(g2t + (size_t)(64 * h_ + 16 * ((wave & 1) * 2 + nn_) + (lane0 & 15)) * 160 + 8 * (lane0 >> 4) + 32 * ks_); } } \
+        if ((d_) == 0) { pf_w[0] = *(const u32x4*)arow_; pf_w[1] = *(const u32x4*)(arow_ + 512); pf_a[0] = *(const u32x4*)(arow_ + 1024); pf_a[1] = *(const u32x4*)(arow_ + 1536);     \
+            _Pragma("unroll") for (int ks_ = 0; ks_ < 5; ++ks_) { pf_g[ks_] = *(const u32x4*)(arow_ + 2048 + 512 * ks_); \
+            if (!fixh) { _Pragma("unroll") for (int nn_ = 0; nn_ < 2; ++nn_) Bg[nn_][ks_] = *(const bf16x8*)(g2t + (size_t)(64 * h_ + 16 * ((wave & 1) * 2 + nn_) + (lane0 & 15)) * 160 + 8 * (lane0 >> 4) + 32 * ks_); } } } \
         _Pragma("unroll") for (int nn_ = 0; nn_ < 2; ++nn_) { const int n_ = 64 * h_ + 16 * ((wave & 1) * 2 + nn_) + (lane0 & 15); \
-            biw[nn_] = F.in[I_W0][((size_t)l * 2 + (d_)) * DA + n_]; bia[nn_] = F.in[I_A0][((size_t)l * 2 + (d_)) * DA + n_]; \
-            _Pragma("unroll") for (int ks_ = 0; ks_ < 2; ++ks_) { Bw[nn_][ks_] = *(const bf16x8*)(w2t + ((size_t)(d_) * 1024 + n_) * 64 + 8 * (lane0 >> 4) + 32 * ks_); Ba[nn_][ks_] = *(const bf16x8*)(a2t + ((size_t)(d_) * 1024 + n_) * 64 + 8 * (lane0 >> 4) + 32 * ks_); } } \
+            if (!fixh) { biw[nn_] = F.in[I_W0][((size_t)l * 2 + (d_)) * DA + n_]; bia[nn_] = F.in[I_A0][((size_t)l * 2 + (d_)) * DA + n_]; } \
+            _Pragma("unroll") for (int ks_ = 0; ks_ < 2; ++ks_) { const size_t fo_ = ((((size_t)(d_) * 64 + (n_ >> 4)) * 2 + ks_) * 64 + lane0) * 8; Bw[nn_][ks_] = *(const bf16x8*)(w2t + fo_); Ba[nn_][ks_] = *(const bf16x8*)(a2t + fo_); } } \
         const int tid_ = wave * 64 + lane0, tau_ = tid_ >> 3, pos_ = (d_) ? 63 - tau_ : tau_; const bf16* rrow_ = PS + (size_t)(R0_ + pos_) * CSH + 64 * h_ + (tid_ & 7) * 8; \
         pf_r = *(const u32x4*)rrow_; pf_k = *(const u32x4*)(rrow_ + DA); pf_v = *(const u32x4*)(rrow_ + 2 * DA); } while (0)
+    float biw2[2][2], bia2[2][2];
+    if (fixh) { int lane0 = lane00; asm volatile("" : "+v"(lane0));
+#pragma unroll
+        for (int dd_ = 0; dd_ < 2; ++dd_)
+#pragma unroll
+            for (int nn_ = 0; nn_ < 2; ++nn_) { const int n_ = 64 * (bx & 15) + 16 * ((wave & 1) * 2 + nn_) + (lane0 & 15); biw2[dd_][nn_] = F.in[I_W0][((size_t)l * 2 + dd_) * DA + n_]; bia2[dd_][nn_] = F.in[I_A0][((size_t)l * 2 + dd_) * DA + n_]; }
+#pragma unroll
+        for (int ks_ = 0; ks_ < 5; ++ks_)
+#pragma unroll
+            for (int nn_ = 0; nn_ < 2; ++nn_) Bg[nn_][ks_] = *(const bf16x8*)(g2t + (size_t)(64 * (bx & 15) + 16 * ((wave & 1) * 2 + nn_) + (lane0 & 15)) * 160 + 8 * (lane0 >> 4) + 32 * ks_); }
     if (bx < (M / 64) * NH) CA_ISSUE(bx, 0);
     int hcur = -1;
     LAS float* HC = (LAS float*)(lds + 14 * T16B + 1280);
@@ -782,7 +844,7 @@
 #pragma unroll
         for (int d = 0; d < 2; ++d) {
             const size_t qi = ((size_t)ci * 16 + h) * 2 + d;
-            const bf16x8 cBw[2][2] = {{Bw[0][0], Bw[0][1]}, {Bw[1][0], Bw[1][1]}}, cBa[2][2] = {{Ba[0][0], Ba[0][1]}, {Ba[1][0], Ba[1][1]}}; const float cbw[2] = {biw[0], biw[1]}, cba[2] = {bia[0], bia[1]};
+            const bf16x8 cBw[2][2] = {{Bw[0][0], Bw[0][1]}, {Bw[1][0], Bw[1][1]}}, cBa[2][2] = {{Ba[0][0], Ba[0][1]}, {Ba[1][0], Ba[1][1]}}; const float cbw[2] = {fixh ? biw2[d][0] : biw[0], fixh ? biw2[d][1] : biw[1]}, cba[2] = {fixh ? bia2[d][0] : bia[0], fixh ? bia2[d][1] : bia[1]};
             u32x4 cw[2] = {pf_w[0], pf_w[1]}, ca[2] = {pf_a[0], pf_a[1]}, cg[5] = {pf_g[0], pf_g[1], pf_g[2], pf_g[3], pf_g[4]}; const u32x4 cr = pf_r, ck = pf_k, cv = pf_v;
             for (int repA = 0; repA < (PROBE_SUB == 1 ? 2 : 1); ++repA) {
             { STG; LAS float* AL = SLOTF(5); LAS float* LW = SLOTF(7);
@@ -845,7 +907,7 @@
               for (int j = 0; j < 4; ++j) { kk[j] = k[j] * ckk[j]; s2 += kk[j] * kk[j]; }
               float ss = s2.x + s2.y;
               ss += SHX(ss, 1); ss += SHX(ss, 2); ss += SHX(ss, 4);
-              const float rn = 1.0f / sqrtf(fmaxf(ss, 1e-24f));
+              const float rn = __builtin_amdgcn_rsqf(fmaxf(ss, 1e-24f));
               f32x2 alv[4], csv[4], csm[4];
               { const f32x4 a0 = *(const LAS f32x4*)(AL + tau * LD32 + c8), a1 = *(const LAS f32x4*)(AL + tau * LD32 + c8 + 4), c0 = *(const LAS f32x4*)(LW + tau * LD32 + c8), c1 = *(const LAS f32x4*)(LW + tau * LD32 + c8 + 4);
                 const int tm = (tau & 15) ? tau - 1 : tau; f32x4 e0 = *(const LAS f32x4*)(LW + tm * LD32 + c8), e1 = *(const LAS f32x4*)(LW + tm * LD32 + c8 + 4);
@@ -879,17 +941,26 @@
             { int nitem = d == 0 ? item : item + G; const int nd = d ^ 1; if (nitem >= (M / 64) * NH) nitem = item; CA_ISSUE(nitem, nd); }
             for (int repB = 0; repB < (PROBE_SUB == 2 ? 2 : 1); ++repB) {
             { STG; bf16x8 aB[2], aA[2], aK[2];
-#pragma unroll
-              for (int ks = 0; ks < 2; ++ks) { aB[ks] = frag_rm(SLOT(2), m0, ks, fr, fq); aA[ks] = frag_rm(SLOT(0), m0, ks, fr, fq); aK[ks] = frag_rm(SLOT(3), m0, ks, fr, fq); }
-#pragma unroll
-              for (int nn = 0; nn < 2; ++nn) { const int n0 = 16 * (np + nn), n = n0 + fr; bf16x8 bA[2], bB[2], bK[2], bR[2];
-#pragma unroll
-                  for (int ks = 0; ks < 2; ++ks) { bA[ks] = frag_rm(SLOT(0), n0, ks, fr, fq); bB[ks] = frag_rm(SLOT(2), n0, ks, fr, fq); bK[ks] = frag_rm(SLOT(3), n0, ks, fr, fq); bR[ks] = frag_rm(SLOT(1), n0, ks, fr, fq); }
-                  f32x4 p0 = mm2(aB, bA, F4Z), p1 = mm2(aA, bB, F4Z), p2 = mm2(aA, bK, F4Z), p3 = mm2(aB, bR, F4Z), p4 = mm2(aK, bR, F4Z), t0;
-#pragma unroll
-                  for (int r = 0; r < 4; ++r) { const int m = m0 + 4 * fq + r;
-                      p0[r] = m < n ? p0[r] : 0.f; p1[r] = n < m ? p1[r] : 0.f; p2[r] = n < m ? p2[r] : 0.f; p3[r] = m <= n ? p3[r] : 0.f; p4[r] = m <= n ? p4[r] : 0.f;
-                      t0[r] = p1[r] + (m == n ? 1.0f : 0.f); }
+              const bool needU = np + 1 >= mt, needL = np <= mt;
+#pragma unroll
+              for (int ks = 0; ks < 2; ++ks) { if (needU) { aB[ks] = frag_rm(SLOT(2), m0, ks, fr, fq); aK[ks] = frag_rm(SLOT(3), m0, ks, fr, fq); } if (needL) aA[ks] = frag_rm(SLOT(0), m0, ks, fr, fq); }
+#pragma unroll
+              for (int nn = 0; nn < 2; ++nn) { const int nt = np + nn, n0 = 16 * nt, n = n0 + fr;
+                  f32x4 p0 = F4Z, p1 = F4Z, p2 = F4Z, p3 = F4Z, p4 = F4Z, t0;
+                  if (nt >= mt) { bf16x8 bA[2], bR[2];
+#pragma unroll
+                      for (int ks = 0; ks < 2; ++ks) { bA[ks] = frag_rm(SLOT(0), n0, ks, fr, fq); bR[ks] = frag_rm(SLOT(1), n0, ks, fr, fq); }
+                      p0 = mm2(aB, bA, F4Z); p3 = mm2(aB, bR, F4Z); p4 = mm2(aK, bR, F4Z); }
+                  if (nt <= mt) { bf16x8 bB[2], bK[2];
+#pragma unroll
+                      for (int ks = 0; ks < 2; ++ks) { bB[ks] = frag_rm(SLOT(2), n0, ks, fr, fq); bK[ks] = frag_rm(SLOT(3), n0, ks, fr, fq); }
+                      p1 = mm2(aA, bB, F4Z); p2 = mm2(aA, bK, F4Z); }
+                  t0 = p1;
+                  if (nt == mt) {
+#pragma unroll
+                      for (int r = 0; r < 4; ++r) { const int m = m0 + 4 * fq + r;
+                          p0[r] = m < n ? p0[r] : 0.f; p1[r] = n < m ? p1[r] : 0.f; p2[r] = n < m ? p2[r] : 0.f; p3[r] = m <= n ? p3[r] : 0.f; p4[r] = m <= n ? p4[r] : 0.f;
+                          t0[r] = p1[r] + (m == n ? 1.0f : 0.f); } }
                   st_nat(SLOT(5), n0, m0, fr, fq, p0); st_nat(SLOT(6), n0, m0, fr, fq, p1); st_nat(SLOT(7), n0, m0, fr, fq, t0);
                   st_nat(SLOT(8), n0, m0, fr, fq, p2); st_nat(SLOT(11), n0, m0, fr, fq, p3); st_nat(SLOT(12), n0, m0, fr, fq, p4); } }
             LBAR();
@@ -1069,7 +1140,7 @@
         const float mean = s * (1.0f / 64.0f); float qv = 0.f; \
         _Pragma("unroll") for (int vtile = 0; vtile < 4; ++vtile) { acc[vtile] = acc[vtile] - mean; const f32x4 a = acc[vtile]; qv += (a[0] * a[0] + a[1] * a[1]) + (a[2] * a[2] + a[3] * a[3]); } \
         qv += SHX(qv, 16); qv += SHX(qv, 32); \
-        const float rstd = 1.0f / sqrtf(qv * (1.0f / 64.0f) + GN_EPS); \
+        const float rstd = __builtin_amdgcn_rsqf(qv * (1.0f / 64.0f) + GN_EPS); \
         const int tau = 16 * nb + fr, pos = d ? 63 - tau : tau; \
         LAS float* Yd = (LAS float*)(lds + d * 17408); \
         _Pragma("unroll") for (int vtile = 0; vtile < 4; ++vtile) { const int v0 = 16 * vtile + 4 * fq; \
@@ -1104,7 +1175,7 @@
         for (int j = 0; j < 4; ++j) { unpack8(*(const u32x4*)(xr + 8 * lane + 512 * j), v[j]);
 #pragma unroll
             for (int e = 0; e < 8; ++e) ss += v[j][e] * v[j][e]; }
-        WAVE_SUM(ss); const float rstd = 1.0f / sqrtf(ss * (1.0f / D) + RMS_EPS);
+        WAVE_SUM(ss); const float rstd = __builtin_amdgcn_rsqf(ss * (1.0f / D) + RMS_EPS);
 #pragma unroll
         for (int j = 0; j < 4; ++j) { const int c = 8 * lane + 512 * j;
             *(f32x4*)(orow + c) = (f32x4){v[j][0], v[j][1], v[j][2], v[j][3]} * rstd * fgv[2 * j];
@@ -1145,7 +1216,7 @@
             EpiP E{P, PINP, CSH}; pg8::gemm_phase<EpiP, pg8::StaticOrder, true, true>(F.lds, g, S, E, F.wave); } SEAM(pb + 1);
         for (int rep = 0; rep < ((PROBE_DUP == 2) ? 2 : 1); ++rep)
         if (IN(pb + 2)) { p_shift(F, l); } SEAM(pb + 2);
-        if (IN(pb + 3)) { for (int rep = 0; rep < ((PROBE_DUP == 3) ? 2 : 1); ++rep) p_chunkA(F, l); } SEAM(pb + 3);
+        if (IN(pb + 3)) { for (int rep = 0; rep < ((PROBE_DUP == 3) ? 2 : 1); ++rep) { if (F.G % 16 == 0) p_chunkA(F, l, true); else p_chunkA(F, l, false); } } SEAM(pb + 3);
         for (int rep = 0; rep < ((PROBE_DUP == 4) ? 2 : 1); ++rep)
         if (IN(pb + 4)) { p_chunkB(F, l);
             for (int rep = 0; rep < ((PROBE_DUP == 13) ? 2 : 1); ++rep) p_gmlp(F, l, F.G > 64 ? (F.bx >= 64 ? F.bx - 64 : -1) : F.bx, F.G > 64 ? F.G - 64 : F.G); } SEAM(pb + 4);
```

After: 9.974 ms. -3.2%, faster.
